# Performance work log

Hardware: AMD Instinct MI355X
Metric: run time of the kernel (lower is better)

## Reference

```python
"""One inference step (DEPTH layers) of a hybrid chunk-causal streaming encoder.

Layer (Hymba-style parallel head groups inside a Conformer macaron block):
  x = x + 1/2 * SwiGLU_1(RMSNorm(x))
  h = RMSNorm(x); z = h @ w_in            (single combined input projection)
      z -> [conv value | conv gate | q | k | v]
      conv group : GLU -> causal depthwise conv (31) -> LayerNorm(channels) -> swish
      attn group : GQA 8q/2kv heads, QK RMS-norm, partial rotary (first 16 of 64 dims),
                   chunk-window mask (own chunk + 2 previous chunks), learned per-head sinks
  x = x + concat(conv_out, attn_out) @ w_out   (single output projection)
  x = x + 1/2 * SwiGLU_2(RMSNorm(x))

Inputs:
  x_prompt    (BATCH, SEQ, D_MODEL)          first frames of new streams, positions 0..SEQ-1
  x_sample    (DEC_BATCH, DEC_SEQ, D_MODEL)  next frames, positions PAST_LEN..PAST_LEN+DEC_SEQ-1
  state_conv  (DEPTH, DEC_BATCH, CONV_WIDTH-1, CONV_CH)     last 30 GLU rows per stream
  cache_k_win (DEPTH, DEC_BATCH, WINDOW, N_KV_HEADS, HEAD_DIM) last 128 keys (normed, rotated)
  cache_v_win (DEPTH, DEC_BATCH, WINDOW, N_KV_HEADS, HEAD_DIM) last 128 values
  weights with a leading DEPTH axis.
Outputs (tuple):
  y_prompt          (BATCH, SEQ, D_MODEL)
  y_sample          (DEC_BATCH, DEC_SEQ, D_MODEL)
  conv_state_prompt (DEPTH, BATCH, CONV_WIDTH-1, CONV_CH)
  k_win_prompt      (DEPTH, BATCH, WINDOW, N_KV_HEADS, HEAD_DIM)
  v_win_prompt      (DEPTH, BATCH, WINDOW, N_KV_HEADS, HEAD_DIM)
  conv_state_sample (DEPTH, DEC_BATCH, CONV_WIDTH-1, CONV_CH)
  k_win_sample      (DEPTH, DEC_BATCH, WINDOW, N_KV_HEADS, HEAD_DIM)
  v_win_sample      (DEPTH, DEC_BATCH, WINDOW, N_KV_HEADS, HEAD_DIM)
"""
import jax, jax.numpy as jnp
from jax import lax

D_MODEL = 1024
BATCH = 4
SEQ = 8192
DEPTH = 1
DEC_BATCH = 32
DEC_SEQ = 16
PAST_LEN = 4096

CHUNK = 64
CONV_CH = 512
CONV_WIDTH = 31
N_HEADS = 8
N_KV_HEADS = 2
HEAD_DIM = 64
Q_PER_KV = N_HEADS // N_KV_HEADS
ATTN_WIDTH = N_HEADS * HEAD_DIM
KV_WIDTH = N_KV_HEADS * HEAD_DIM
MIX_WIDTH = CONV_CH + ATTN_WIDTH
IN_COLS = 2 * CONV_CH + ATTN_WIDTH + 2 * KV_WIDTH
SPLITS = [CONV_CH, 2 * CONV_CH, 2 * CONV_CH + ATTN_WIDTH, 2 * CONV_CH + ATTN_WIDTH + KV_WIDTH]
WINDOW = 128
WINDOW_CHUNKS = WINDOW // CHUNK
ROPE_DIM = HEAD_DIM // 4
ROPE_THETA = 500000.0
D_FF = 2816
EPS = 1e-6


def rms_norm(x, g):
    xf = x.astype(jnp.float32)
    y = xf * lax.rsqrt(jnp.mean(xf * xf, axis=-1, keepdims=True) + EPS)
    return (y * g.astype(jnp.float32)).astype(x.dtype)


def layer_norm(x, g, b):
    xf = x.astype(jnp.float32)
    mu = jnp.mean(xf, axis=-1, keepdims=True)
    xc = xf - mu
    y = xc * lax.rsqrt(jnp.mean(xc * xc, axis=-1, keepdims=True) + EPS)
    return (y * g.astype(jnp.float32) + b.astype(jnp.float32)).astype(x.dtype)


def swiglu_ffn(x, g, w_up, w_down):
    a, b = jnp.split(rms_norm(x, g) @ w_up, 2, axis=-1)
    return (jax.nn.silu(a) * b) @ w_down


def partial_rope(x, pos):
    half = ROPE_DIM // 2
    inv = jnp.power(jnp.float32(ROPE_THETA), -jnp.arange(half, dtype=jnp.float32) / half)
    ang = pos.astype(jnp.float32)[:, None] * inv[None, :]
    cos = jnp.cos(ang)[:, None, :]
    sin = jnp.sin(ang)[:, None, :]
    xf = x.astype(jnp.float32)
    x1, x2 = xf[..., :half], xf[..., half:ROPE_DIM]
    out = jnp.concatenate([x1 * cos - x2 * sin, x2 * cos + x1 * sin, xf[..., ROPE_DIM:]], axis=-1)
    return out.astype(x.dtype)


def sink_attend(q, k, v, key_valid, sinks):
    s = jnp.einsum('bnqhgd,bnkhd->bnhgqk', q, k, preferred_element_type=jnp.float32) * (HEAD_DIM ** -0.5)
    if key_valid is not None:
        s = jnp.where(key_valid[None, :, None, None, None, :], s, -jnp.inf)
    sink = jnp.broadcast_to(sinks.astype(jnp.float32).reshape(1, 1, N_KV_HEADS, Q_PER_KV, 1, 1), s.shape[:-1] + (1,))
    p = jax.nn.softmax(jnp.concatenate([s, sink], axis=-1), axis=-1)[..., :-1]
    return jnp.einsum('bnhgqk,bnkhd->bnqhgd', p.astype(v.dtype), v)


def banded_window_attention(q, k, v, sinks):
    B, T = q.shape[:2]
    n_c = T // CHUNK
    qb = q.reshape(B, n_c, CHUNK, N_KV_HEADS, Q_PER_KV, HEAD_DIM)

    def band(t):
        tc = t.reshape(B, n_c, CHUNK, N_KV_HEADS, HEAD_DIM)
        tp = jnp.pad(tc, ((0, 0), (WINDOW_CHUNKS, 0), (0, 0), (0, 0), (0, 0)))
        return jnp.concatenate([tp[:, j:j + n_c] for j in range(WINDOW_CHUNKS + 1)], axis=2)

    kb, vb = band(k), band(v)
    key_chunk = jnp.arange(n_c)[:, None] - WINDOW_CHUNKS + jnp.arange(WINDOW_CHUNKS + 1)[None, :]
    valid = jnp.repeat(key_chunk >= 0, CHUNK, axis=1)
    o = sink_attend(qb, kb, vb, valid, sinks)
    return o.reshape(B, T, ATTN_WIDTH)


def conv_tail(u_hist, w_dw, b_dw, g_cn, b_cn):
    y = lax.conv_general_dilated(u_hist, w_dw[:, None, :], window_strides=(1,), padding='VALID',
                                 dimension_numbers=('NWC', 'WIO', 'NWC'), feature_group_count=CONV_CH)
    return jax.nn.silu(layer_norm(y + b_dw, g_cn, b_cn))


def encoder_layer(x, pos, conv_prev, k_prev, v_prev, g_ff1, w_ff1_in, w_ff1_out, g_mix, w_in, g_q, g_k,
                  sinks, w_dw, b_dw, g_cn, b_cn, w_out, g_ff2, w_ff2_in, w_ff2_out):
    B, T, _ = x.shape
    x = x + 0.5 * swiglu_ffn(x, g_ff1, w_ff1_in, w_ff1_out)
    z = rms_norm(x, g_mix) @ w_in
    cv, cg, q, k, v = jnp.split(z, SPLITS, axis=-1)
    u = cv * jax.nn.sigmoid(cg)
    if conv_prev is None:
        conv_prev = jnp.zeros((B, CONV_WIDTH - 1, CONV_CH), u.dtype)
    u_hist = jnp.concatenate([conv_prev, u], axis=1)
    c_out = conv_tail(u_hist, w_dw, b_dw, g_cn, b_cn)
    new_conv = u_hist[:, -(CONV_WIDTH - 1):]
    q = partial_rope(rms_norm(q.reshape(B, T, N_HEADS, HEAD_DIM), g_q), pos)
    k = partial_rope(rms_norm(k.reshape(B, T, N_KV_HEADS, HEAD_DIM), g_k), pos)
    v = v.reshape(B, T, N_KV_HEADS, HEAD_DIM)
    if k_prev is None:
        a_out = banded_window_attention(q, k, v, sinks)
        k_all, v_all = k, v
    else:
        k_all = jnp.concatenate([k_prev, k], axis=1)
        v_all = jnp.concatenate([v_prev, v], axis=1)
        qs = q.reshape(B, 1, T, N_KV_HEADS, Q_PER_KV, HEAD_DIM)
        a_out = sink_attend(qs, k_all[:, None], v_all[:, None], None, sinks).reshape(B, T, ATTN_WIDTH)
    x = x + jnp.concatenate([c_out, a_out], axis=-1) @ w_out
    x = x + 0.5 * swiglu_ffn(x, g_ff2, w_ff2_in, w_ff2_out)
    return x, new_conv, k_all[:, -WINDOW:], v_all[:, -WINDOW:]


def setup_inputs(seed: int = 0) -> dict:
    key = jax.random.key(seed)
    ks = jax.random.split(key, 24)
    f32 = jnp.float32
    nrm = lambda k, shape, s: jax.random.normal(k, shape, f32) * s
    L = DEPTH
    return {
        "x_prompt": nrm(ks[0], (BATCH, SEQ, D_MODEL), 1.0),
        "x_sample": nrm(ks[1], (DEC_BATCH, DEC_SEQ, D_MODEL), 1.0),
        "state_conv": nrm(ks[2], (L, DEC_BATCH, CONV_WIDTH - 1, CONV_CH), 0.5),
        "cache_k_win": nrm(ks[3], (L, DEC_BATCH, WINDOW, N_KV_HEADS, HEAD_DIM), 1.0),
        "cache_v_win": nrm(ks[4], (L, DEC_BATCH, WINDOW, N_KV_HEADS, HEAD_DIM), 1.0),
        "g_ff1": 1.0 + nrm(ks[5], (L, D_MODEL), 0.02),
        "w_ff1_in": nrm(ks[6], (L, D_MODEL, 2 * D_FF), D_MODEL ** -0.5),
        "w_ff1_out": nrm(ks[7], (L, D_FF, D_MODEL), D_FF ** -0.5),
        "g_mix": 1.0 + nrm(ks[8], (L, D_MODEL), 0.02),
        "w_in": nrm(ks[9], (L, D_MODEL, IN_COLS), D_MODEL ** -0.5),
        "g_q": 1.0 + nrm(ks[10], (L, HEAD_DIM), 0.02),
        "g_k": 1.0 + nrm(ks[11], (L, HEAD_DIM), 0.02),
        "sinks": nrm(ks[12], (L, N_HEADS), 0.5),
        "w_dw": nrm(ks[13], (L, CONV_WIDTH, CONV_CH), CONV_WIDTH ** -0.5),
        "b_dw": nrm(ks[14], (L, CONV_CH), 0.02),
        "g_cn": 1.0 + nrm(ks[15], (L, CONV_CH), 0.02),
        "b_cn": nrm(ks[16], (L, CONV_CH), 0.02),
        "w_out": nrm(ks[17], (L, MIX_WIDTH, D_MODEL), MIX_WIDTH ** -0.5),
        "g_ff2": 1.0 + nrm(ks[18], (L, D_MODEL), 0.02),
        "w_ff2_in": nrm(ks[19], (L, D_MODEL, 2 * D_FF), D_MODEL ** -0.5),
        "w_ff2_out": nrm(ks[20], (L, D_FF, D_MODEL), D_FF ** -0.5),
    }


def reference(x_prompt, x_sample, state_conv, cache_k_win, cache_v_win, g_ff1, w_ff1_in, w_ff1_out,
              g_mix, w_in, g_q, g_k, sinks, w_dw, b_dw, g_cn, b_cn, w_out, g_ff2, w_ff2_in, w_ff2_out):
    pos_p = jnp.arange(x_prompt.shape[1], dtype=jnp.int32)
    pos_s = PAST_LEN + jnp.arange(x_sample.shape[1], dtype=jnp.int32)
    hp, hs = x_prompt, x_sample
    cp_l, kp_l, vp_l, cs_l, kss_l, vs_l = [], [], [], [], [], []
    for l in range(DEPTH):
        w = (g_ff1[l], w_ff1_in[l], w_ff1_out[l], g_mix[l], w_in[l], g_q[l], g_k[l], sinks[l], w_dw[l],
             b_dw[l], g_cn[l], b_cn[l], w_out[l], g_ff2[l], w_ff2_in[l], w_ff2_out[l])
        hp, cp, kp, vp = encoder_layer(hp, pos_p, None, None, None, *w)
        hs, cs, kss, vs = encoder_layer(hs, pos_s, state_conv[l], cache_k_win[l], cache_v_win[l], *w)
        cp_l.append(cp); kp_l.append(kp); vp_l.append(vp)
        cs_l.append(cs); kss_l.append(kss); vs_l.append(vs)
    conv_state_prompt = jnp.stack(cp_l)
    k_win_prompt = jnp.stack(kp_l)
    v_win_prompt = jnp.stack(vp_l)
    conv_state_sample = jnp.stack(cs_l)
    k_win_sample = jnp.stack(kss_l)
    v_win_sample = jnp.stack(vs_l)
    return (hp, hs, conv_state_prompt, k_win_prompt, v_win_prompt, conv_state_sample, k_win_sample, v_win_sample)
```

## Files before the change

kernel.hip:

```cpp
#include <hip/hip_runtime.h>
#include <cstdio>
#include <cstdint>
#include <cmath>

#define LAS __attribute__((address_space(3)))
typedef unsigned short bf16_t;
typedef short bf16x8 __attribute__((ext_vector_type(8)));
typedef float f32x4 __attribute__((ext_vector_type(4)));
typedef float f32x2 __attribute__((ext_vector_type(2)));
typedef unsigned u32x4 __attribute__((ext_vector_type(4)));
typedef unsigned u32x2 __attribute__((ext_vector_type(2)));
typedef int i32x4 __attribute__((ext_vector_type(4)));

constexpr int D = 1024, TP = 8192, NBP = 4, NBS = 32, TS = 16, MP = NBP * TP, MS = NBS * TS, M = MP + MS;
constexpr int FF = 2816, NUP = 2 * FF, NIN = 1792, CC = 512, HD = 64, PAST = 4096;
constexpr int CW = 31, HIST = CW - 1, WIN = 128;
constexpr int KSROWS = 160;
constexpr int USROWS = HIST + TS;
constexpr float EPS = 1e-6f;
constexpr float LOG2E = 1.4426950408889634f;
constexpr float QSCALE = 0.125f * LOG2E;

constexpr size_t O_YP = 0, O_YS = (size_t)MP * D, O_CSP = O_YS + (size_t)MS * D, O_KWP = O_CSP + (size_t)NBP * HIST * CC,
                 O_VWP = O_KWP + (size_t)NBP * WIN * 128, O_CSS = O_VWP + (size_t)NBP * WIN * 128, O_KWS = O_CSS + (size_t)NBS * HIST * CC,
                 O_VWS = O_KWS + (size_t)NBS * WIN * 128, O_END = O_VWS + (size_t)NBS * WIN * 128;

constexpr size_t al(size_t x) { return (x + 4095) & ~(size_t)4095; }
constexpr size_t WS_CTL = 0;
constexpr size_t WS_W1T = 1u << 20;
constexpr size_t WS_W2T = WS_W1T + al((size_t)NUP * D * 2);
constexpr size_t WS_WINT = WS_W2T + al((size_t)D * FF * 2);
constexpr size_t WS_WOT = WS_WINT + al((size_t)NIN * D * 2);
constexpr size_t WS_W3T = WS_WOT + al((size_t)D * D * 2);
constexpr size_t WS_W4T = WS_W3T + al((size_t)NUP * D * 2);
constexpr size_t WS_ROPE = WS_W4T + al((size_t)D * FF * 2);
constexpr size_t WS_SSQ0 = WS_ROPE + al((size_t)TP * 8 * 8);
constexpr size_t WS_SSQ1 = WS_SSQ0 + al((size_t)M * 16 * 4);
constexpr size_t WS_SSQ2 = WS_SSQ1 + al((size_t)M * 16 * 4);
constexpr size_t WS_KS = WS_SSQ2 + al((size_t)M * 16 * 4);
constexpr size_t WS_VTS = WS_KS + al((size_t)NBS * KSROWS * 128 * 2);
constexpr size_t WS_US = WS_VTS + al((size_t)NBS * 128 * KSROWS * 2);
constexpr size_t WS_AB = WS_US + al((size_t)NBS * USROWS * CC * 2);
constexpr size_t WS_X1 = WS_AB + al((size_t)M * D * 2);
constexpr size_t WS_ACT = WS_X1 + al((size_t)M * D * 4);
constexpr size_t WS_A8 = WS_X1;
constexpr size_t WS_W3Q = WS_A8 + al((size_t)M * D);
constexpr size_t WS_W1Q = WS_W3Q + al((size_t)NUP * D);
constexpr size_t WS_RS = WS_W1Q + al((size_t)NUP * D);
constexpr size_t WS_CS3 = WS_RS + al((size_t)M * 4);
constexpr size_t WS_CS1 = WS_CS3 + al((size_t)NUP * 4);
static_assert(WS_CS1 + (size_t)NUP * 4 <= WS_ACT, "int8 operands fit in the f32 scratch");
constexpr size_t WS_END = WS_ACT + al((size_t)M * FF * 2);
constexpr size_t WS_UP = WS_ACT;
constexpr size_t WS_Q = WS_UP + al((size_t)MP * CC * 2);
constexpr size_t WS_KP = WS_Q + al((size_t)M * 512 * 2);
constexpr size_t WS_VTP = WS_KP + al((size_t)MP * 128 * 2);
constexpr size_t WS_MIX = WS_VTP + al((size_t)MP * 128 * 2);
static_assert(WS_MIX + (size_t)M * D * 2 <= WS_END, "overlay fits");

constexpr int LDS_BYTES = 155648;
constexpr int SSQ_LDS_OFF = 131072;

__device__ __forceinline__ unsigned cvt_pk_bf16(float lo, float hi) { unsigned r; asm volatile("v_cvt_pk_bf16_f32 %0, %1, %2" : "=v"(r) : "v"(lo), "v"(hi)); return r; }
__device__ __forceinline__ float bf2f(bf16_t h) { return __uint_as_float((unsigned)h << 16); }
__device__ __forceinline__ bf16_t f2bf(float f) { return (bf16_t)(cvt_pk_bf16(f, 0.f) & 0xffffu); }
__device__ __forceinline__ float silu_f(float a) { return a * __builtin_amdgcn_rcpf(1.0f + __builtin_amdgcn_exp2f(-a * LOG2E)); }
__device__ __forceinline__ float sigmoid_f(float a) { return __builtin_amdgcn_rcpf(1.0f + __builtin_amdgcn_exp2f(-a * LOG2E)); }
__device__ __forceinline__ float sum_rows4(float x) {
    float a = x, b = x;
    asm volatile("s_nop 1\n\tv_permlane16_swap_b32 %0, %1" : "+v"(a), "+v"(b));
    float t = a + b; a = t; b = t;
    asm volatile("s_nop 1\n\tv_permlane32_swap_b32 %0, %1" : "+v"(a), "+v"(b));
    return a + b;
}
__device__ __forceinline__ float max_rows4(float x) {
    float a = x, b = x;
    asm volatile("s_nop 1\n\tv_permlane16_swap_b32 %0, %1" : "+v"(a), "+v"(b));
    float t = fmaxf(a, b); a = t; b = t;
    asm volatile("s_nop 1\n\tv_permlane32_swap_b32 %0, %1" : "+v"(a), "+v"(b));
    return fmaxf(a, b);
}
__device__ __forceinline__ float dpp_max8(float v) {
    v = fmaxf(v, __builtin_bit_cast(float, __builtin_amdgcn_update_dpp(0, __builtin_bit_cast(int, v), 0xB1, 0xF, 0xF, true)));
    v = fmaxf(v, __builtin_bit_cast(float, __builtin_amdgcn_update_dpp(0, __builtin_bit_cast(int, v), 0x4E, 0xF, 0xF, true)));
    v = fmaxf(v, __builtin_bit_cast(float, __builtin_amdgcn_update_dpp(0, __builtin_bit_cast(int, v), 0x141, 0xF, 0xF, true)));
    return v;
}
__device__ __forceinline__ float dpp_max16(float v) {
    v = dpp_max8(v);
    return fmaxf(v, __builtin_bit_cast(float, __builtin_amdgcn_update_dpp(0, __builtin_bit_cast(int, v), 0x140, 0xF, 0xF, true)));
}
__device__ __forceinline__ float dpp_row_sum(float v) {
    v += __builtin_bit_cast(float, __builtin_amdgcn_update_dpp(0, __builtin_bit_cast(int, v), 0xB1, 0xF, 0xF, true));
    v += __builtin_bit_cast(float, __builtin_amdgcn_update_dpp(0, __builtin_bit_cast(int, v), 0x4E, 0xF, 0xF, true));
    v += __builtin_bit_cast(float, __builtin_amdgcn_update_dpp(0, __builtin_bit_cast(int, v), 0x124, 0xF, 0xF, true));
    v += __builtin_bit_cast(float, __builtin_amdgcn_update_dpp(0, __builtin_bit_cast(int, v), 0x128, 0xF, 0xF, true));
    return v;
}
__device__ __forceinline__ void wave_sum2(float& a, float& b) {
    a = dpp_row_sum(a); b = dpp_row_sum(b);
    a = sum_rows4(a); b = sum_rows4(b);
}
__device__ __forceinline__ float row_rstd(const float* ssq, int r) {
    const f32x4* p = (const f32x4*)(ssq + (size_t)r * 16);
    const f32x4 a = p[0], b = p[1], c = p[2], d = p[3];
    const f32x4 s = (a + b) + (c + d);
    return rsqrtf(((s.x + s.y) + (s.z + s.w)) * (1.0f / D) + EPS);
}

__device__ __forceinline__ int lane_now() { int l; asm volatile("v_mbcnt_lo_u32_b32 %0, -1, 0\n\tv_mbcnt_hi_u32_b32 %0, -1, %0" : "=v"(l)); return l; }
namespace pg8 {
constexpr int BM = 256, BK = 64, HALF = 128, HTB = HALF * BK * 2, STAGE_BYTES = 8 * HTB, NXCD = 8, WGM = 8;
__host__ __device__ __forceinline__ int lds_byte(int r, int c) { const int st = (r >> 4) * 2 + (c >> 5), rr = r & 15, cc = c & 31, ob = rr * 64 + cc * 2; return st * 1024 + (ob ^ (((ob >> 9) & 1) << 5)); }
__host__ __device__ __forceinline__ void stage_rc(int b, int& R, int& C) { const int st = b / 1024, sb = b % 1024, swz = sb ^ (((sb >> 9) & 1) << 5); R = (st >> 1) * 16 + swz / 64; C = (st & 1) * 32 + (swz % 64) / 2; }
__host__ __device__ __forceinline__ int perm32(int rho) { const int n = rho >> 4, i = rho & 15; return 8 * (i >> 2) + 4 * n + (i & 3); }

struct Unit { int pm, pn; };
struct Gemm { const bf16_t* A; const bf16_t* Bt; int M, N, K; };

struct StaticOrder {
    int nM, nN, nwg, G, c, wgm;
    __host__ __device__ void init(int M_, int N_, int G_, int c_, int wgm_ = WGM) { nM = M_ / BM; nN = N_ / BM; nwg = nM * nN; G = G_; c = c_; wgm = wgm_; }
    __host__ __device__ bool next(int i, Unit& u) const {
        const long L = (long)i * G + c; if (L >= nwg) return false;
        int wgid = (int)L; { const int q = nwg / NXCD, r = nwg % NXCD, xcd = wgid % NXCD, off = wgid / NXCD; wgid = (xcd < r ? xcd * (q + 1) : r * (q + 1) + (xcd - r) * q) + off; }
        const int nig = wgm * nN, gid = wgid / nig, fm = gid * wgm, gsz = (nM - fm) < wgm ? (nM - fm) : wgm;
        u.pm = fm + ((wgid % nig) % gsz); u.pn = (wgid % nig) / gsz; return true;
    }
    __device__ __forceinline__ void a_ready(const Unit&) const {}
    __device__ __forceinline__ void done(const Unit&) const {}
};

__device__ __forceinline__ f32x4 mma16(bf16x8 b, bf16x8 a, f32x4 c) { return __builtin_amdgcn_mfma_f32_16x16x32_bf16(b, a, c, 0, 0, 0); }
__device__ __forceinline__ i32x4 mma16(bf16x8 b, bf16x8 a, i32x4 c) { return __builtin_amdgcn_mfma_i32_16x16x64_i8(__builtin_bit_cast(i32x4, b), __builtin_bit_cast(i32x4, a), c, 0, 0, 0); }
template <bool I8> struct AccT { typedef f32x4 type; };
template <> struct AccT<true> { typedef i32x4 type; };
template <class Epi, class Sched, bool ALIGN_EPI, bool SP2, bool I8 = false>
__device__ __forceinline__ void gemm_phase(LAS unsigned char* lds, const Gemm g, const Sched& S, const Epi& E, int wave_) {
    static_assert(ALIGN_EPI && SP2, "only the aligned-epilogue, two-MFMA-cluster schedule is kept");
    const int tid = wave_ * 64 + lane_now();
    const int wid = wave_, lane = tid & 63, wr = wid >> 2, wc = wid & 3, fr = lane & 15, fq = lane >> 4;
    const int K = g.K, nt = K / BK;
    unsigned voffA, voffB;
    { int R, C; stage_rc(tid * 16, R, C); const int Rb = Epi::PERM ? ((R & ~31) + perm32(R & 31)) : R; voffA = (unsigned)(R * K + C) * 2u; voffB = (unsigned)(Rb * K + C) * 2u; }
    const __amdgpu_buffer_rsrc_t srdA = __builtin_amdgcn_make_buffer_rsrc((void*)g.A, (short)0, -1, 0x00020000);
    const __amdgpu_buffer_rsrc_t srdB = __builtin_amdgcn_make_buffer_rsrc((void*)g.Bt, (short)0, -1, 0x00020000);
    const unsigned kstep = BK * 2u, hstep = (unsigned)HALF * (unsigned)K * 2u, tstep = 2u * hstep, pstep = 64u * (unsigned)K * 2u;
    const unsigned ldsb = (unsigned)(size_t)lds + (unsigned)wid * 1024u;
    const int aoff = lds_byte(wr * 64 + fr, fq * 8), boff = lds_byte(wc * 32 + fr, fq * 8);
#define PG8_SA(b, h) (((b) * 2 + (h)) * HTB)
#define PG8_SB(b, h) ((4 + (b) * 2 + (h)) * HTB)
#define PG8_STAGE(bufoff, srd, soff, voff) do { _Pragma("unroll") for (int _i = 0; _i < 2; ++_i) \
        asm volatile("s_add_u32 m0, %0, %4\n\ts_nop 0\n\tbuffer_load_dwordx4 %1, %2, %3 offen lds" :: "s"(ldsb), "v"(voff), "s"(srd), "s"((soff) + _i * pstep), "n"((bufoff) + _i * 8192) : "m0", "scc", "memory"); } while (0)
#define PG8_STA(b, h, soff) PG8_STAGE(PG8_SA(b, h), srdA, soff, voffA)
#define PG8_STB(b, h, soff) PG8_STAGE(PG8_SB(b, h), srdB, soff, voffB)
#define PG8_LDA(dst, b, h) do { _Pragma("unroll") for (int m = 0; m < 4; ++m) _Pragma("unroll") for (int k = 0; k < 2; ++k) dst[m][k] = *(const LAS bf16x8*)(lds + PG8_SA(b, h) + aoff + m * 2048 + k * 1024); } while (0)
#define PG8_LDB(dst, b, h) do { _Pragma("unroll") for (int n = 0; n < 2; ++n) _Pragma("unroll") for (int k = 0; k < 2; ++k) dst[n][k] = *(const LAS bf16x8*)(lds + PG8_SB(b, h) + boff + n * 2048 + k * 1024); } while (0)
#define PG8_MMA(ai, bj, At, Bt) do { __builtin_amdgcn_s_setprio(1); _Pragma("unroll") for (int m = 0; m < 4; ++m) _Pragma("unroll") for (int n = 0; n < 2; ++n) _Pragma("unroll") for (int k = 0; k < 2; ++k) \
        acc[ai][bj][m][n] = mma16(Bt[n][k], At[m][k], acc[ai][bj][m][n]); __builtin_amdgcn_s_setprio(0); } while (0)
#define PG8_MMAZ(ai, bj, At, Bt) do { __builtin_amdgcn_s_setprio(1); _Pragma("unroll") for (int m = 0; m < 4; ++m) _Pragma("unroll") for (int n = 0; n < 2; ++n) { \
        acc[ai][bj][m][n] = mma16(Bt[n][0], At[m][0], acc_t{}); acc[ai][bj][m][n] = mma16(Bt[n][1], At[m][1], acc[ai][bj][m][n]); } __builtin_amdgcn_s_setprio(0); } while (0)
#define PG8_WAIT_V(n) asm volatile("s_waitcnt vmcnt(%0)" :: "n"(n) : "memory")
#define PG8_WAIT_L(n) asm volatile("s_waitcnt lgkmcnt(" #n ")" ::: "memory")
#define PG8_BAR __builtin_amdgcn_s_barrier()
#define PG8_SCHED __builtin_amdgcn_sched_barrier(0)
#ifndef PG8_RELAX
#define PG8_RELAX 1
#endif
#define PG8_WAIT_R(relaxed, nst) do { if (relaxed) PG8_WAIT_V(8 + PG8_RELAX * (nst)); else PG8_WAIT_V(8); } while (0)
#define PG8_TRIP(first, relaxed, nst) do { \
            PG8_LDB(B0, 0, 0); PG8_LDB(B1, 0, 1); PG8_SCHED; PG8_LDA(At, 0, 0); if (!(first)) PG8_STA(1, 1, a1 + hstep); \
            PG8_WAIT_R(relaxed, nst); PG8_WAIT_L(0); PG8_BAR; PG8_MMA(0, 0, At, B0); PG8_MMA(0, 1, At, B1); PG8_BAR; PG8_SCHED; \
            PG8_LDA(At, 0, 1); PG8_STB(0, 0, b2); PG8_STB(0, 1, b2 + hstep); PG8_STA(0, 0, a2); \
            PG8_WAIT_R(relaxed, nst); PG8_WAIT_L(0); PG8_BAR; PG8_MMA(1, 0, At, B0); PG8_MMA(1, 1, At, B1); PG8_BAR; PG8_SCHED; \
            PG8_LDB(B0, 1, 0); PG8_LDB(B1, 1, 1); PG8_SCHED; PG8_LDA(At, 1, 0); PG8_STA(0, 1, a2 + hstep); \
            PG8_WAIT_R(relaxed, nst); PG8_WAIT_L(0); PG8_BAR; PG8_MMA(0, 0, At, B0); PG8_MMA(0, 1, At, B1); PG8_BAR; PG8_SCHED; \
            PG8_LDA(At, 1, 1); PG8_STB(1, 0, b3); PG8_STB(1, 1, b3 + hstep); PG8_STA(1, 0, a3); \
            PG8_WAIT_V(8); PG8_WAIT_L(0); PG8_BAR; PG8_MMA(1, 0, At, B0); PG8_MMA(1, 1, At, B1); PG8_BAR; PG8_SCHED; } while (0)
    constexpr bool EARLY = Epi::NST > 0;
    Unit cur, nxt; int ui = 0;
    if (!S.next(0, cur)) return;
    typedef typename AccT<I8>::type acc_t;
    acc_t acc[2][2][4][2];
    bf16x8 At[4][2], B0[2][2], B1[2][2];
    unsigned cA = (unsigned)cur.pm * tstep, cB = (unsigned)cur.pn * tstep;
    S.a_ready(cur);
    PG8_STB(0, 0, cB); PG8_STB(0, 1, cB + hstep); PG8_STA(0, 0, cA); PG8_STA(0, 1, cA + hstep);
    if (wr == 1) PG8_BAR;
    PG8_WAIT_V(2); PG8_BAR;
    PG8_STB(1, 0, cB + kstep); PG8_STA(1, 0, cA + kstep); PG8_STB(1, 1, cB + hstep + kstep);
    if constexpr (EARLY) { PG8_STA(1, 1, cA + hstep + kstep); PG8_WAIT_V(8); } else { PG8_WAIT_V(6); }
    PG8_BAR;
#pragma unroll
    for (int a = 0; a < 2; ++a)
#pragma unroll
        for (int b = 0; b < 2; ++b)
#pragma unroll
            for (int m = 0; m < 4; ++m)
#pragma unroll
                for (int n = 0; n < 2; ++n) acc[a][b][m][n] = acc_t{};
    for (;;) {
        const bool has_next = S.next(ui + 1, nxt);
        const unsigned nA = has_next ? (unsigned)nxt.pm * tstep : cA, nB = has_next ? (unsigned)nxt.pn * tstep : cB;
        for (int t = 0; t < nt; t += 2) {
            const bool last = (t == nt - 2), first = EARLY && (t == 0), relaxed = first && ui > 0;
            const unsigned a1 = cA + (unsigned)(t + 1) * kstep;
            const unsigned a2 = last ? nA : cA + (unsigned)(t + 2) * kstep, b2 = last ? nB : cB + (unsigned)(t + 2) * kstep;
            const unsigned a3 = a2 + kstep, b3 = b2 + kstep;
            if (last && has_next) S.a_ready(nxt);
            if (last) E.prefetch(cur, wid, lane, lds);
            PG8_TRIP(first, relaxed, Epi::NST);
        }
        if constexpr (EARLY) PG8_STA(1, 1, nA + kstep + hstep);
        if (wr == 0) PG8_BAR;
        E(acc, cur, wr, wc, fr, fq); S.done(cur);
        if (!has_next) break;
#pragma unroll
        for (int a = 0; a < 2; ++a)
#pragma unroll
            for (int b = 0; b < 2; ++b)
#pragma unroll
                for (int m = 0; m < 4; ++m)
#pragma unroll
                    for (int n = 0; n < 2; ++n) acc[a][b][m][n] = acc_t{};
        cur = nxt; cA = nA; cB = nB; ++ui;
        if (wr == 1) PG8_BAR;
    }
    PG8_WAIT_V(0);
    PG8_BAR;
#undef PG8_SA
#undef PG8_SB
#undef PG8_STAGE
#undef PG8_STA
#undef PG8_STB
#undef PG8_LDA
#undef PG8_LDB
#undef PG8_MMA
#undef PG8_MMAZ
#undef PG8_TRIP
#undef PG8_WAIT_R
#undef PG8_WAIT_V
#undef PG8_WAIT_L
#undef PG8_BAR
#undef PG8_SCHED
}
}

typedef const f32x4 (&AccRef)[2][2][4][2];
#define EPI_BIG_CALL() \
    __device__ __forceinline__ void operator()(AccRef acc, const pg8::Unit& u, int wr, int wc, int fr, int fq) const { \
        { const int l_ = lane_now(); fr = l_ & 15; fq = (l_ >> 4) & 3; }     \
        const int row0 = u.pm * 256 + wr * 64 + fr; \
        _Pragma("unroll") for (int gq = 0; gq < 8 / PF; ++gq) { \
            Pre p[PF]; \
            asm volatile("" ::: "memory"); \
            _Pragma("unroll") for (int i = 0; i < PF; ++i) { const int rg = gq * PF + i; p[i] = pre_big(row0 + (rg >> 2) * 128 + (rg & 3) * 16, u.pn, wc, fq); }     \
            asm volatile("" ::: "memory"); \
            _Pragma("unroll") for (int i = 0; i < PF; ++i) { const int rg = gq * PF + i; \
                rows(acc[rg >> 2][0][rg & 3][0], acc[rg >> 2][0][rg & 3][1], acc[rg >> 2][1][rg & 3][0], acc[rg >> 2][1][rg & 3][1], row0 + (rg >> 2) * 128 + (rg & 3) * 16, u.pn, wc, fq, p[i]); } } \
    }
__device__ __forceinline__ f32x4 ssq_quarter(const float* ssq, int r, int fq) { return *(const f32x4*)(ssq + (size_t)r * 16 + 4 * fq); }
__device__ __forceinline__ float rstd_from(const f32x4& q) {
    float s = (q.x + q.y) + (q.z + q.w);
    s = sum_rows4(s);
    return rsqrtf(s * (1.0f / D) + EPS);
}

__device__ __forceinline__ void ssq_prefetch(const float* ssq, int pm, int wid, int lane, LAS unsigned char* lds) {
    asm volatile("" : "+v"(lane));
#pragma unroll
    for (int i = 0; i < 2; ++i)
        __builtin_amdgcn_global_load_lds((const unsigned*)(ssq + ((size_t)pm * 256 + wid * 32 + i * 16) * 16 + lane * 4), (LAS unsigned*)(lds + SSQ_LDS_OFF + (wid * 32 + i * 16) * 64), 16, 0, 0);
}
struct EpiSwiglu {
    static constexpr bool PERM = true; static constexpr int PF = 8; static constexpr int NST = 8;
    bf16_t* O; const float* ssq; LAS unsigned char* lds;
    struct Pre { f32x4 q; };
    __device__ __forceinline__ Pre pre(int r, int pn, int wc, int fq) const { Pre p; p.q = ssq_quarter(ssq, r, fq); return p; }
    __device__ __forceinline__ Pre pre_big(int r, int pn, int wc, int fq) const { Pre p; p.q = *(const LAS f32x4*)(lds + SSQ_LDS_OFF + (r & 255) * 64 + fq * 16); return p; }
    __device__ __forceinline__ void prefetch(const pg8::Unit& u, int wid, int lane, LAS unsigned char* l) const { ssq_prefetch(ssq, u.pm, wid, lane, l); }
    __device__ __forceinline__ void rows(const f32x4& c00, const f32x4& c01, const f32x4& c10, const f32x4& c11, int r, int pn, int wc, int fq, const Pre& p) const {
        const float rs = rstd_from(p.q);
        float o[8];
#pragma unroll
        for (int j = 0; j < 4; ++j) { o[j] = silu_f(c00[j] * rs) * (c10[j] * rs); o[4 + j] = silu_f(c01[j] * rs) * (c11[j] * rs); }
        u32x4 w; w.x = cvt_pk_bf16(o[0], o[1]); w.y = cvt_pk_bf16(o[2], o[3]); w.z = cvt_pk_bf16(o[4], o[5]); w.w = cvt_pk_bf16(o[6], o[7]);
        { bf16_t* dst_ = O + (size_t)r * FF + pn * 128 + wc * 32 + 8 * fq;
          asm volatile("global_store_dwordx4 %0, %1, off sc1\n\ts_nop 1" :: "v"(dst_), "v"(w) : "memory"); }
    }
    EPI_BIG_CALL()
};

struct EpiSwigluI8 {
    static constexpr bool PERM = true; static constexpr int NST = 8;
    bf16_t* O; const float* rs; const float* cs; LAS unsigned char* lds;
    struct Pre { float sa; };
    __device__ __forceinline__ Pre pre(int r, int pn, int wc, int fq) const { Pre p; p.sa = rs[r]; return p; }
    __device__ __forceinline__ void prefetch(const pg8::Unit& u, int wid, int lane, LAS unsigned char* l) const {
        asm volatile("" : "+v"(lane));
        if (wid == 0) __builtin_amdgcn_global_load_lds((const unsigned*)(rs + (size_t)u.pm * 256 + lane * 4), (LAS unsigned*)(l + SSQ_LDS_OFF), 16, 0, 0);
        if (wid == 1) __builtin_amdgcn_global_load_lds((const unsigned*)(cs + (size_t)u.pn * 256 + lane * 4), (LAS unsigned*)(l + SSQ_LDS_OFF + 1024), 16, 0, 0);
    }
    __device__ __forceinline__ void emit(const f32x4& c00, const f32x4& c01, const f32x4& c10, const f32x4& c11, float sa, const f32x4& w00, const f32x4& w01, const f32x4& w10, const f32x4& w11,
                                         int r, int pn, int wc, int fq) const {
        float o[8];
#pragma unroll
        for (int j = 0; j < 4; ++j) { o[j] = silu_f(c00[j] * (sa * w00[j])) * (c10[j] * (sa * w10[j])); o[4 + j] = silu_f(c01[j] * (sa * w01[j])) * (c11[j] * (sa * w11[j])); }
        u32x4 w; w.x = cvt_pk_bf16(o[0], o[1]); w.y = cvt_pk_bf16(o[2], o[3]); w.z = cvt_pk_bf16(o[4], o[5]); w.w = cvt_pk_bf16(o[6], o[7]);
        { bf16_t* dst_ = O + (size_t)r * FF + pn * 128 + wc * 32 + 8 * fq;
          asm volatile("global_store_dwordx4 %0, %1, off sc1\n\ts_nop 1" :: "v"(dst_), "v"(w) : "memory"); }
    }
    __device__ __forceinline__ void rows(const f32x4& c00, const f32x4& c01, const f32x4& c10, const f32x4& c11, int r, int pn, int wc, int fq, const Pre& p) const {
        const float* cp = cs + (size_t)pn * 256 + wc * 32 + 8 * fq;
        emit(c00, c01, c10, c11, p.sa, *(const f32x4*)cp, *(const f32x4*)(cp + 4), *(const f32x4*)(cp + 128), *(const f32x4*)(cp + 132), r, pn, wc, fq);
    }
    template <class AccTy> __device__ __forceinline__ void operator()(const AccTy (&acc)[2][2][4][2], const pg8::Unit& u, int wr, int wc, int fr, int fq) const {
        { const int l_ = lane_now(); fr = l_ & 15; fq = (l_ >> 4) & 3; }
        const int row0 = u.pm * 256 + wr * 64 + fr;
        LAS const float* lr = (LAS const float*)(lds + SSQ_LDS_OFF); LAS const float* lc = lr + 256 + wc * 32 + 8 * fq;
        const f32x4 w00 = *(LAS const f32x4*)lc, w01 = *(LAS const f32x4*)(lc + 4), w10 = *(LAS const f32x4*)(lc + 128), w11 = *(LAS const f32x4*)(lc + 132);
        f32x2 NW[4], WW[4];
        NW[0] = (f32x2){w00[0], w00[1]} * (-LOG2E); NW[1] = (f32x2){w00[2], w00[3]} * (-LOG2E); NW[2] = (f32x2){w01[0], w01[1]} * (-LOG2E); NW[3] = (f32x2){w01[2], w01[3]} * (-LOG2E);
        WW[0] = (f32x2){w00[0], w00[1]} * (f32x2){w10[0], w10[1]}; WW[1] = (f32x2){w00[2], w00[3]} * (f32x2){w10[2], w10[3]};
        WW[2] = (f32x2){w01[0], w01[1]} * (f32x2){w11[0], w11[1]}; WW[3] = (f32x2){w01[2], w01[3]} * (f32x2){w11[2], w11[3]};
#pragma unroll
        for (int rg = 0; rg < 8; ++rg) {
            const int ai = rg >> 2, m = rg & 3, r = row0 + ai * 128 + m * 16;
            const float sa = lr[r & 255], inv = __builtin_amdgcn_rcpf(sa);
            unsigned pk[4];
#pragma unroll
            for (int p = 0; p < 4; ++p) {
                const AccTy& cg = acc[ai][0][m][p >> 1]; const AccTy& cu = acc[ai][1][m][p >> 1]; const int j = (p & 1) * 2;
                const f32x2 G = (f32x2){(float)cg[j], (float)cg[j + 1]} * sa, U = (f32x2){(float)cu[j], (float)cu[j + 1]};
                const f32x2 T = G * NW[p];
                f32x2 E; E.x = __builtin_amdgcn_exp2f(T.x); E.y = __builtin_amdgcn_exp2f(T.y);
                const f32x2 Dn = E * inv + inv;
                f32x2 R; R.x = __builtin_amdgcn_rcpf(Dn.x); R.y = __builtin_amdgcn_rcpf(Dn.y);
                const f32x2 O = ((G * U) * WW[p]) * R;
                pk[p] = cvt_pk_bf16(O.x, O.y);
            }
            u32x4 w; w.x = pk[0]; w.y = pk[1]; w.z = pk[2]; w.w = pk[3];
            { bf16_t* dst_ = O_at(r, u.pn, wc, fq);
              asm volatile("global_store_dwordx4 %0, %1, off sc1\n\ts_nop 1" :: "v"(dst_), "v"(w) : "memory"); }
        }
    }
    __device__ __forceinline__ bf16_t* O_at(int r, int pn, int wc, int fq) const { return O + (size_t)r * FF + pn * 128 + wc * 32 + 8 * fq; }
};

template <int MODE> struct EpiResid {
    static constexpr bool PERM = true; static constexpr int PF = (MODE == 0) ? 2 : 4;
    static constexpr int NST = (MODE == 2) ? 16 : (MODE == 1) ? 12 : 6;
    const float* resP; const float* resS;
    float* out; bf16_t* xb; float* ssq; float scale;
    struct Pre { f32x4 r00, r01, r10, r11; u32x4 a, b; };
    __device__ __forceinline__ Pre pre(int r, int pn, int wc, int fq) const {
        Pre p; const size_t off = (size_t)r * D + pn * 256 + wc * 32 + 8 * fq;
        if (MODE == 0) { const float* rbase = (r >= MP) ? resS - (size_t)MP * D : resP;
            p.r00 = *(const f32x4*)(rbase + off); p.r01 = *(const f32x4*)(rbase + off + 4); p.r10 = *(const f32x4*)(rbase + off + 128); p.r11 = *(const f32x4*)(rbase + off + 132); }
        else { p.a = *(const u32x4*)(xb + off); p.b = *(const u32x4*)(xb + off + 128); }
        return p;
    }
    __device__ __forceinline__ Pre pre_big(int r, int pn, int wc, int fq) const { return pre(r, pn, wc, fq); }
    __device__ __forceinline__ void prefetch(const pg8::Unit&, int, int, LAS unsigned char*) const {}
    __device__ __forceinline__ void rows(const f32x4& c00, const f32x4& c01, const f32x4& c10, const f32x4& c11, int r, int pn, int wc, int fq, const Pre& p) const {
        const size_t off = (size_t)r * D + pn * 256 + wc * 32 + 8 * fq;
        f32x4 r00, r01, r10, r11;
        if (MODE == 0) { r00 = p.r00; r01 = p.r01; r10 = p.r10; r11 = p.r11; }
        else {
            const u32x4 a = p.a, b = p.b;
            r00 = (f32x4){__uint_as_float(a.x << 16), __uint_as_float(a.x & 0xffff0000u), __uint_as_float(a.y << 16), __uint_as_float(a.y & 0xffff0000u)};
            r01 = (f32x4){__uint_as_float(a.z << 16), __uint_as_float(a.z & 0xffff0000u), __uint_as_float(a.w << 16), __uint_as_float(a.w & 0xffff0000u)};
            r10 = (f32x4){__uint_as_float(b.x << 16), __uint_as_float(b.x & 0xffff0000u), __uint_as_float(b.y << 16), __uint_as_float(b.y & 0xffff0000u)};
            r11 = (f32x4){__uint_as_float(b.z << 16), __uint_as_float(b.z & 0xffff0000u), __uint_as_float(b.w << 16), __uint_as_float(b.w & 0xffff0000u)};
        }
        const f32x4 y00 = r00 + c00 * scale, y01 = r01 + c01 * scale, y10 = r10 + c10 * scale, y11 = r11 + c11 * scale;
        if (MODE == 2) {
            __builtin_nontemporal_store(y00, (f32x4*)(out + off)); __builtin_nontemporal_store(y01, (f32x4*)(out + off + 4)); __builtin_nontemporal_store(y10, (f32x4*)(out + off + 128)); __builtin_nontemporal_store(y11, (f32x4*)(out + off + 132));
        } else {
            u32x4 w0, w1;
            w0.x = cvt_pk_bf16(y00[0], y00[1]); w0.y = cvt_pk_bf16(y00[2], y00[3]); w0.z = cvt_pk_bf16(y01[0], y01[1]); w0.w = cvt_pk_bf16(y01[2], y01[3]);
            w1.x = cvt_pk_bf16(y10[0], y10[1]); w1.y = cvt_pk_bf16(y10[2], y10[3]); w1.z = cvt_pk_bf16(y11[0], y11[1]); w1.w = cvt_pk_bf16(y11[2], y11[3]);
            *(u32x4*)(xb + off) = w0; *(u32x4*)(xb + off + 128) = w1;
            float ss = (y00[0] * y00[0] + y00[1] * y00[1]) + (y00[2] * y00[2] + y00[3] * y00[3]) + (y01[0] * y01[0] + y01[1] * y01[1]) + (y01[2] * y01[2] + y01[3] * y01[3])
                     + (y10[0] * y10[0] + y10[1] * y10[1]) + (y10[2] * y10[2] + y10[3] * y10[3]) + (y11[0] * y11[0] + y11[1] * y11[1]) + (y11[2] * y11[2] + y11[3] * y11[3]);
            ss = sum_rows4(ss);
            if (fq == 0) ssq[(size_t)r * 16 + pn * 4 + wc] = ss;
        }
    }
    EPI_BIG_CALL()
};

struct EpiInProj {
    static constexpr bool PERM = true; static constexpr int PF = 1; static constexpr int NST = 0;
    unsigned char* ws; const float* gq; const float* gk; float* out; LAS unsigned char* lds;
    struct Pre { f32x4 q; };
    __device__ __forceinline__ Pre pre(int r, int pn, int wc, int fq) const { Pre p; p.q = ssq_quarter((const float*)(ws + WS_SSQ1), r, fq); return p; }
    __device__ __forceinline__ Pre pre_big(int r, int pn, int wc, int fq) const { Pre p; p.q = *(const LAS f32x4*)(lds + SSQ_LDS_OFF + (r & 255) * 64 + fq * 16); return p; }
    __device__ __forceinline__ void prefetch(const pg8::Unit& u, int wid, int lane, LAS unsigned char* l) const { ssq_prefetch((const float*)(ws + WS_SSQ1), u.pm, wid, lane, l); }
    __device__ __forceinline__ void rows(const f32x4& c00, const f32x4& c01, const f32x4& c10, const f32x4& c11, int r, int pn, int wc, int fq, const Pre& p) const {
        const bool sample = r >= MP;
        int b, t, pos;
        if (sample) { const int rr = r - MP; b = rr >> 4; t = rr & 15; pos = PAST + t; } else { b = r >> 13; t = r & (TP - 1); pos = t; }
        const float rs = rstd_from(p.q);
        if (pn < 4) {
            const int ch0 = pn * 128 + wc * 32 + 8 * fq;
            float o[8];
#pragma unroll
            for (int j = 0; j < 4; ++j) { o[j] = (c00[j] * rs) * sigmoid_f(c10[j] * rs); o[4 + j] = (c01[j] * rs) * sigmoid_f(c11[j] * rs); }
            u32x4 w; w.x = cvt_pk_bf16(o[0], o[1]); w.y = cvt_pk_bf16(o[2], o[3]); w.z = cvt_pk_bf16(o[4], o[5]); w.w = cvt_pk_bf16(o[6], o[7]);
            bf16_t* ud = sample ? (bf16_t*)(ws + WS_US) + ((size_t)(b * USROWS + HIST + t)) * CC + ch0 : (bf16_t*)(ws + WS_UP) + (size_t)r * CC + ch0;
            *(u32x4*)ud = w;
            float* dst = nullptr;
            if (sample) dst = out + O_CSS + ((size_t)(b * HIST + (HIST - TS) + t)) * CC + ch0;
            else if (t >= TP - HIST) dst = out + O_CSP + ((size_t)(b * HIST + (t - (TP - HIST)))) * CC + ch0;
            if (dst) { *(f32x4*)dst = (f32x4){o[0], o[1], o[2], o[3]}; *(f32x4*)(dst + 4) = (f32x4){o[4], o[5], o[6], o[7]}; }
        } else if (pn < 6 || wc < 2) {
            const bool isq = pn < 6;
            const int h = isq ? (pn - 4) * 4 + wc : wc;
            const float* gg = isq ? gq : gk;
            const f32x4 g00 = *(const f32x4*)(gg + 8 * fq), g01 = *(const f32x4*)(gg + 8 * fq + 4), g10 = *(const f32x4*)(gg + 32 + 8 * fq), g11 = *(const f32x4*)(gg + 32 + 8 * fq + 4);
            const float osc = isq ? QSCALE : 1.0f;
            f32x4 v00 = c00 * rs, v01 = c01 * rs, v10 = c10 * rs, v11 = c11 * rs;
            float ss = (v00[0] * v00[0] + v00[1] * v00[1]) + (v00[2] * v00[2] + v00[3] * v00[3]) + (v01[0] * v01[0] + v01[1] * v01[1]) + (v01[2] * v01[2] + v01[3] * v01[3])
                     + (v10[0] * v10[0] + v10[1] * v10[1]) + (v10[2] * v10[2] + v10[3] * v10[3]) + (v11[0] * v11[0] + v11[1] * v11[1]) + (v11[2] * v11[2] + v11[3] * v11[3]);
            ss = sum_rows4(ss);
            const float hn = rsqrtf(ss * (1.0f / HD) + EPS);
            v00 = v00 * hn * g00; v01 = v01 * hn * g01; v10 = v10 * hn * g10; v11 = v11 * hn * g11;
            f32x4 p0, p1;
#pragma unroll
            for (int j = 0; j < 4; ++j) { p0[j] = __shfl_xor(v00[j], 16); p1[j] = __shfl_xor(v01[j], 16);     }
            if (fq < 2) {
                const f32x2* rp = (const f32x2*)(ws + WS_ROPE) + (size_t)pos * 8;
                const float sg = (fq == 0) ? -1.0f : 1.0f;
#pragma unroll
                for (int j = 0; j < 4; ++j) {
                    const f32x2 cs0 = rp[j], cs1 = rp[4 + j];
                    v00[j] = v00[j] * cs0.x + sg * p0[j] * cs0.y;
                    v01[j] = v01[j] * cs1.x + sg * p1[j] * cs1.y;
                }
            }
            u32x4 w0, w1;
            w0.x = cvt_pk_bf16(v00[0] * osc, v00[1] * osc); w0.y = cvt_pk_bf16(v00[2] * osc, v00[3] * osc); w0.z = cvt_pk_bf16(v01[0] * osc, v01[1] * osc); w0.w = cvt_pk_bf16(v01[2] * osc, v01[3] * osc);
            w1.x = cvt_pk_bf16(v10[0] * osc, v10[1] * osc); w1.y = cvt_pk_bf16(v10[2] * osc, v10[3] * osc); w1.z = cvt_pk_bf16(v11[0] * osc, v11[1] * osc); w1.w = cvt_pk_bf16(v11[2] * osc, v11[3] * osc);
            if (isq) {
                bf16_t* dst = (bf16_t*)(ws + WS_Q) + (size_t)r * 512 + h * 64 + 8 * fq;
                *(u32x4*)dst = w0; *(u32x4*)(dst + 32) = w1;
            } else {
                bf16_t* dst = sample ? (bf16_t*)(ws + WS_KS) + ((size_t)(b * KSROWS + WIN + t)) * 128 + h * 64 + 8 * fq : (bf16_t*)(ws + WS_KP) + (size_t)r * 128 + h * 64 + 8 * fq;
                *(u32x4*)dst = w0; *(u32x4*)(dst + 32) = w1;
                float* od = nullptr;
                if (sample) od = out + O_KWS + ((size_t)((b * WIN + (WIN - TS) + t) * 2 + h)) * 64 + 8 * fq;
                else if (t >= TP - WIN) od = out + O_KWP + ((size_t)((b * WIN + (t - (TP - WIN))) * 2 + h)) * 64 + 8 * fq;
                if (od) { *(f32x4*)od = v00; *(f32x4*)(od + 4) = v01; *(f32x4*)(od + 32) = v10; *(f32x4*)(od + 36) = v11; }
            }
        } else {
            const int kh = wc - 2;
            const f32x4 v00 = c00 * rs, v01 = c01 * rs, v10 = c10 * rs, v11 = c11 * rs;
            bf16_t* vt; size_t vs;
            if (sample) { vt = (bf16_t*)(ws + WS_VTS) + ((size_t)((b * 2 + kh) * 64)) * KSROWS + WIN + t; vs = KSROWS; }
            else { vt = (bf16_t*)(ws + WS_VTP) + ((size_t)((b * 2 + kh) * (TP / 64) + (t >> 6))) * 4096 + (t & 63); vs = 64; }
#pragma unroll
            for (int j = 0; j < 4; ++j) {
                vt[(size_t)(8 * fq + j) * vs] = f2bf(v00[j]); vt[(size_t)(8 * fq + 4 + j) * vs] = f2bf(v01[j]);
                vt[(size_t)(32 + 8 * fq + j) * vs] = f2bf(v10[j]); vt[(size_t)(32 + 8 * fq + 4 + j) * vs] = f2bf(v11[j]);
            }
            float* od = nullptr;
            if (sample) od = out + O_VWS + ((size_t)((b * WIN + (WIN - TS) + t) * 2 + kh)) * 64 + 8 * fq;
            else if (t >= TP - WIN) od = out + O_VWP + ((size_t)((b * WIN + (t - (TP - WIN))) * 2 + kh)) * 64 + 8 * fq;
            if (od) { *(f32x4*)od = v00; *(f32x4*)(od + 4) = v01; *(f32x4*)(od + 32) = v10; *(f32x4*)(od + 36) = v11; }
        }
    }
    EPI_BIG_CALL()
};

template <int KS, int MT, bool I8, class Epi>
__device__ __forceinline__ void small_gemm(const bf16_t* A, const bf16_t* Bt, int N, int K, const Epi& E, LAS unsigned char* lds, int bid, int G, int wave, int lane, int wpc_in = 0) {
    constexpr int MTN = MS / (16 * MT);
    const int NT = MTN * (N / 256) * 4, NI = NT * KS, wpc = wpc_in ? wpc_in : (NI + G - 1) / G, nb = K / 64;
    asm volatile("" : "+v"(lane));
    const int fr = lane & 15, g = lane >> 4;
    for (int i0 = 0; i0 < wpc; i0 += 8) {
        const int i = i0 + wave, item = bid * wpc + i;
        const bool active = (i < wpc) && (item < NI);
        const int t = active ? item / KS : 0, ksl = item % KS;
        const int mt = t % MTN, nq = t / MTN, pn = nq >> 2, wc = nq & 3;
        const int r = MP + mt * (16 * MT) + fr;
        typedef typename pg8::AccT<I8>::type acc_t;
        acc_t acc[MT][2][2];
#pragma unroll
        for (int mi = 0; mi < MT; ++mi)
#pragma unroll
            for (int bj = 0; bj < 2; ++bj)
#pragma unroll
                for (int n = 0; n < 2; ++n) acc[mi][bj][n] = acc_t{};
        if (active) {
            const int b0 = (nb * ksl) / KS, b1 = (nb * (ksl + 1)) / KS;
            const bf16_t* ap = A + (size_t)r * K + g * 8;
            const bf16_t* bp = Bt + (size_t)(pn * 256 + wc * 32 + 8 * (fr >> 2) + (fr & 3)) * K + g * 8;
            bf16x8 afA[2][MT], bfA[2][2][2], afB[2][MT], bfB[2][2][2];
#define SG_LOAD(af, bf, kb) do { const int k0_ = (kb) * 64; _Pragma("unroll") for (int s_ = 0; s_ < 2; ++s_) { \
            _Pragma("unroll") for (int mi = 0; mi < MT; ++mi) af[s_][mi] = *(const bf16x8*)(ap + (size_t)(16 * mi) * K + k0_ + s_ * 32); \
            _Pragma("unroll") for (int bj = 0; bj < 2; ++bj) _Pragma("unroll") for (int n = 0; n < 2; ++n) bf[s_][bj][n] = *(const bf16x8*)(bp + (size_t)(4 * n + 128 * bj) * K + k0_ + s_ * 32); } } while (0)
#define SG_MMA(af, bf) do { _Pragma("unroll") for (int s_ = 0; s_ < 2; ++s_) _Pragma("unroll") for (int bj = 0; bj < 2; ++bj) _Pragma("unroll") for (int n = 0; n < 2; ++n) { \
            _Pragma("unroll") for (int mi = 0; mi < MT; ++mi) acc[mi][bj][n] = pg8::mma16(bf[s_][bj][n], af[s_][mi], acc[mi][bj][n]); } } while (0)
            SG_LOAD(afA, bfA, b0);
            for (int kb = b0; kb < b1; kb += 2) {
                const int kb1 = (kb + 1 < b1) ? kb + 1 : b1 - 1, kb2 = (kb + 2 < b1) ? kb + 2 : b1 - 1;
                __builtin_amdgcn_sched_barrier(0);
                SG_LOAD(afB, bfB, kb1);
                __builtin_amdgcn_sched_barrier(0);
                SG_MMA(afA, bfA);
                __builtin_amdgcn_sched_barrier(0);
                SG_LOAD(afA, bfA, kb2);
                __builtin_amdgcn_sched_barrier(0);
                if (kb + 1 < b1) SG_MMA(afB, bfB);
            }
#undef SG_LOAD
#undef SG_MMA
        }
        if constexpr (KS > 1) {
            static_assert(KS == 1 || KS == 8, "KS: 1 or 8 (all eight waves of the workgroup on one tile)");
            LAS acc_t* red = (LAS acc_t*)lds;
            if (ksl != 0) {
#pragma unroll
                for (int mi = 0; mi < MT; ++mi)
#pragma unroll
                    for (int bj = 0; bj < 2; ++bj)
#pragma unroll
                        for (int n = 0; n < 2; ++n) red[(ksl - 1) * (MT * 256) + ((mi * 2 + bj) * 2 + n) * 64 + lane] = acc[mi][bj][n];
            }
            __syncthreads();
            if (ksl == 0) {
#pragma unroll
                for (int q = 0; q < KS - 1; ++q)
#pragma unroll
                    for (int mi = 0; mi < MT; ++mi)
#pragma unroll
                        for (int bj = 0; bj < 2; ++bj)
#pragma unroll
                            for (int n = 0; n < 2; ++n) acc[mi][bj][n] += red[q * (MT * 256) + ((mi * 2 + bj) * 2 + n) * 64 + lane];
            }
            __syncthreads();
        }
        if (active && ksl == 0) {
#pragma unroll
            for (int mi = 0; mi < MT; ++mi) { const typename Epi::Pre p = E.pre(r + 16 * mi, pn, wc, g);
                E.rows(__builtin_convertvector(acc[mi][0][0], f32x4), __builtin_convertvector(acc[mi][0][1], f32x4), __builtin_convertvector(acc[mi][1][0], f32x4), __builtin_convertvector(acc[mi][1][1], f32x4), r + 16 * mi, pn, wc, g, p); }
        }
    }
}

struct TItem { const float* W; const float* g; bf16_t* WT; int Nsrc, srccol0, K, destrow0, k0; };
__device__ __forceinline__ void p0_tload(const TItem& t, float (&v)[32], int lane) {
#pragma unroll
    for (int i = 0; i < 32; ++i) { const int kk = 2 * i + (lane >> 5); v[i] = t.W[(size_t)(t.k0 + kk) * t.Nsrc + t.srccol0 + (lane & 31)]; }
}
__device__ __forceinline__ void p0_tfinish(const TItem& t, const float (&v)[32], LAS float* scr, int lane) {
#pragma unroll
    for (int i = 0; i < 32; ++i) { const int kk = 2 * i + (lane >> 5); scr[kk * 33 + (lane & 31)] = v[i]; }
    asm volatile("s_waitcnt lgkmcnt(0)" ::: "memory");
    const int c = lane & 7;
    f32x4 g0 = (f32x4){1.f, 1.f, 1.f, 1.f}, g1 = g0;
    if (t.g) { g0 = *(const f32x4*)(t.g + t.k0 + 8 * c); g1 = *(const f32x4*)(t.g + t.k0 + 8 * c + 4); }
#pragma unroll
    for (int j = 0; j < 4; ++j) { const int n = (lane >> 3) + 8 * j; const LAS float* sp = scr + (8 * c) * 33 + n;
        u32x4 o; o.x = cvt_pk_bf16(sp[0 * 33] * g0.x, sp[1 * 33] * g0.y); o.y = cvt_pk_bf16(sp[2 * 33] * g0.z, sp[3 * 33] * g0.w); o.z = cvt_pk_bf16(sp[4 * 33] * g1.x, sp[5 * 33] * g1.y); o.w = cvt_pk_bf16(sp[6 * 33] * g1.z, sp[7 * 33] * g1.w);
        *(u32x4*)(t.WT + (size_t)(t.destrow0 + n) * t.K + t.k0 + 8 * c) = o; }
    asm volatile("s_waitcnt lgkmcnt(0)" ::: "memory");
}
__device__ __forceinline__ int src_up(int nb) { const int pn = nb >> 3, p0 = (nb & 7) * 32, bj = p0 >> 7; return bj * FF + pn * 128 + (p0 & 127); }
__device__ __forceinline__ int src_in(int nb) {
    const int pn = nb >> 3, p0 = (nb & 7) * 32, bj = p0 >> 7, wc = (p0 & 127) >> 5;
    if (pn < 4) return bj * CC + pn * 128 + wc * 32;
    if (pn < 6) return 1024 + ((pn - 4) * 4 + wc) * 64 + bj * 32;
    return (wc < 2) ? 1536 + wc * 64 + bj * 32 : 1664 + (wc - 2) * 64 + bj * 32;
}

struct Args { const float* in[21]; float* out; unsigned char* ws; float inv[8]; };
typedef const __attribute__((address_space(4))) Args& ArgsRef;
__device__ __forceinline__ const __attribute__((address_space(4))) Args* args_now() {
#if defined(__HIP_DEVICE_COMPILE__)
    auto p = (const __attribute__((address_space(4))) Args*)__builtin_amdgcn_kernarg_segment_ptr(); asm volatile("" : "+s"(p)); return p;
#else
    return nullptr;
#endif
}

constexpr int I_UP = (D / 64) * (NUP / 32), I_DN = (FF / 64) * (D / 32), I_IN = (D / 64) * (NIN / 32), I_O = (D / 64) * (D / 32);
constexpr int NITEMS = 2 * I_UP + 2 * I_DN + I_IN + I_O;
constexpr int NITEMS_EARLY = I_UP + I_DN + I_IN + I_O;
__device__ __forceinline__ TItem p0_decode(ArgsRef a, int it) {
    unsigned char* ws = a.ws; int r = it < NITEMS ? it : NITEMS - 1; TItem t;
    if (r < I_UP) { const int nblk = NUP / 32, kb = r / nblk, nb = r % nblk; t = TItem{a.in[6], a.in[5], (bf16_t*)(ws + WS_W1T), NUP, src_up(nb), D, nb * 32, kb * 64}; return t; } r -= I_UP;
    if (r < I_DN) { const int nblk = D / 32, kb = r / nblk, nb = r % nblk; t = TItem{a.in[7], nullptr, (bf16_t*)(ws + WS_W2T), D, nb * 32, FF, nb * 32, kb * 64}; return t; } r -= I_DN;
    if (r < I_IN) { const int nblk = NIN / 32, kb = r / nblk, nb = r % nblk; t = TItem{a.in[9], a.in[8], (bf16_t*)(ws + WS_WINT), NIN, src_in(nb), D, nb * 32, kb * 64}; return t; } r -= I_IN;
    if (r < I_O) { const int nblk = D / 32, kb = r / nblk, nb = r % nblk; t = TItem{a.in[17], nullptr, (bf16_t*)(ws + WS_WOT), D, nb * 32, D, nb * 32, kb * 64}; return t; } r -= I_O;
    if (r < I_UP) { const int nblk = NUP / 32, kb = r / nblk, nb = r % nblk; t = TItem{a.in[19], a.in[18], (bf16_t*)(ws + WS_W3T), NUP, src_up(nb), D, nb * 32, kb * 64}; return t; } r -= I_UP;
    { const int nblk = D / 32, kb = r / nblk, nb = r % nblk; t = TItem{a.in[20], nullptr, (bf16_t*)(ws + WS_W4T), D, nb * 32, FF, nb * 32, kb * 64}; return t; }
}
__device__ __forceinline__ void weights_convert(ArgsRef a, LAS unsigned char* lds, int it0, int it1, int gw, int NGW, int wave, int lane) {
    LAS float* scr = (LAS float*)(lds + wave * 16896);
    for (int it = it0 + gw; it < it1; it += 2 * NGW) {
        const TItem t0 = p0_decode(a, it), t1 = p0_decode(a, it + NGW < it1 ? it + NGW : it);
        float v0[32], v1[32];
        p0_tload(t0, v0, lane); p0_tload(t1, v1, lane);
        p0_tfinish(t0, v0, scr, lane);
        if (it + NGW < it1) p0_tfinish(t1, v1, scr + 64 * 33, lane);
    }
}


__device__ __forceinline__ void w8_strip(const float* W, const float* g, signed char* Wq, float* cs, int nb, LAS unsigned char* lds, int wave, int lane) {
    LAS float* scr = (LAS float*)(lds + wave * 16896);
    LAS float* red = (LAS float*)(lds + 139264);
    const int src0 = src_up(nb), k0 = 128 * wave, c = lane & 7;
    TItem t0{W, nullptr, nullptr, NUP, src0, D, 0, k0}, t1{W, nullptr, nullptr, NUP, src0, D, 0, k0 + 64};
    float v0[32], v1[32];
    p0_tload(t0, v0, lane); p0_tload(t1, v1, lane);
#pragma unroll
    for (int i = 0; i < 32; ++i) { const int kk = 2 * i + (lane >> 5); scr[kk * 33 + (lane & 31)] = v0[i]; scr[64 * 33 + kk * 33 + (lane & 31)] = v1[i]; }
    asm volatile("s_waitcnt lgkmcnt(0)" ::: "memory");
    float val[2][4][8]; float mx[4];
#pragma unroll
    for (int h = 0; h < 2; ++h) { const f32x4 ga = *(const f32x4*)(g + k0 + 64 * h + 8 * c), gb = *(const f32x4*)(g + k0 + 64 * h + 8 * c + 4);
#pragma unroll
        for (int j = 0; j < 4; ++j) { const LAS float* sp = scr + h * (64 * 33) + (8 * c) * 33 + (lane >> 3) + 8 * j;
#pragma unroll
            for (int i = 0; i < 8; ++i) val[h][j][i] = sp[i * 33] * (i < 4 ? ga[i] : gb[i - 4]); } }
#pragma unroll
    for (int j = 0; j < 4; ++j) { float m = 0.f;
#pragma unroll
        for (int h = 0; h < 2; ++h)
#pragma unroll
            for (int i = 0; i < 8; ++i) m = fmaxf(m, fabsf(val[h][j][i]));
        m = dpp_max8(m);
        mx[j] = m; }
    if (c == 0) {
#pragma unroll
        for (int j = 0; j < 4; ++j) red[wave * 32 + (lane >> 3) + 8 * j] = mx[j]; }
    __syncthreads();
#pragma unroll
    for (int j = 0; j < 4; ++j) { float m = 0.f;
#pragma unroll
        for (int w = 0; w < 8; ++w) m = fmaxf(m, red[w * 32 + (lane >> 3) + 8 * j]);
        mx[j] = m; }
#pragma unroll
    for (int j = 0; j < 4; ++j) { const int n = (lane >> 3) + 8 * j; const float inv = mx[j] > 0.f ? 127.0f / mx[j] : 0.f;
        if (wave == 0 && c == 0) cs[nb * 32 + n] = mx[j] > 0.f ? mx[j] * (1.0f / 127.0f) : 1.0f;
#pragma unroll
        for (int h = 0; h < 2; ++h) { unsigned lo = 0u, hi = 0u;
#pragma unroll
            for (int i = 0; i < 4; ++i) { lo |= ((unsigned)(int)rintf(val[h][j][i] * inv) & 0xffu) << (8 * i); hi |= ((unsigned)(int)rintf(val[h][j][4 + i] * inv) & 0xffu) << (8 * i); }
            *(u32x2*)(Wq + (size_t)(nb * 32 + n) * D + k0 + 64 * h + 8 * c) = (u32x2){lo, hi}; } }
    __syncthreads();
}
template <int NR> __device__ __forceinline__ void q8_rows(unsigned char* ws, const float* ssq, int m0, int lane) {
    const bf16_t* AB = (const bf16_t*)(ws + WS_AB); signed char* A8 = (signed char*)(ws + WS_A8); float* RS = (float*)(ws + WS_RS);
    u32x4 xa[NR], xb[NR]; float sq[NR];
#pragma unroll
    for (int q = 0; q < NR; ++q) { const bf16_t* row = AB + (size_t)(m0 + q) * D; xa[q] = *(const u32x4*)(row + 8 * lane); xb[q] = *(const u32x4*)(row + 512 + 8 * lane); sq[q] = lane < 16 ? ssq[(size_t)(m0 + q) * 16 + lane] : 0.f; }
#pragma unroll
    for (int q = 0; q < NR; ++q) {
        float s = dpp_row_sum(sq[q]); s = __builtin_bit_cast(float, __builtin_amdgcn_readfirstlane(__builtin_bit_cast(int, s)));
        const float rstd = rsqrtf(s * (1.0f / D) + EPS);
        float v[16];
#pragma unroll
        for (int i = 0; i < 4; ++i) { const unsigned a = xa[q][i], b = xb[q][i];
            v[2 * i] = __uint_as_float(a << 16) * rstd; v[2 * i + 1] = __uint_as_float(a & 0xffff0000u) * rstd; v[8 + 2 * i] = __uint_as_float(b << 16) * rstd; v[8 + 2 * i + 1] = __uint_as_float(b & 0xffff0000u) * rstd; }
        float m = 0.f;
#pragma unroll
        for (int i = 0; i < 16; ++i) m = fmaxf(m, fabsf(v[i]));
        m = dpp_max16(m); m = max_rows4(m);
        const float inv = m > 0.f ? 127.0f / m : 0.f;
        unsigned p[4];
#pragma unroll
        for (int i = 0; i < 4; ++i) { unsigned w = 0u;
#pragma unroll
            for (int e = 0; e < 4; ++e) w |= ((unsigned)(int)rintf(v[4 * i + e] * inv) & 0xffu) << (8 * e);
            p[i] = w; }
        signed char* orow = A8 + (size_t)(m0 + q) * D;
        *(u32x2*)(orow + 8 * lane) = (u32x2){p[0], p[1]}; *(u32x2*)(orow + 512 + 8 * lane) = (u32x2){p[2], p[3]};
        if (lane == 0) RS[m0 + q] = m > 0.f ? m * (1.0f / 127.0f) : 1.0f;
    }
}
template <int NR> __device__ __forceinline__ void x_rows(ArgsRef a, int m0, int lane) {
    bf16_t* AB = (bf16_t*)(a.ws + WS_AB); float* ssq0 = (float*)(a.ws + WS_SSQ0);
    f32x4 v[NR][4];
#pragma unroll
    for (int q = 0; q < NR; ++q) { const int m = m0 + q;
        const float* xrow = (m < MP) ? a.in[0] + (size_t)m * D : a.in[1] + (size_t)(m - MP) * D;
        const f32x4* xr = (const f32x4*)xrow + lane;
#pragma unroll
        for (int j = 0; j < 4; ++j) v[q][j] = xr[64 * j]; }
    float t[NR + 1];
#pragma unroll
    for (int q = 0; q < NR; ++q) { float s = 0.f;
#pragma unroll
        for (int j = 0; j < 4; ++j) s += (v[q][j].x * v[q][j].x + v[q][j].y * v[q][j].y) + (v[q][j].z * v[q][j].z + v[q][j].w * v[q][j].w);
        t[q] = s; }
    t[NR] = 0.f;
#pragma unroll
    for (int q = 0; q < NR; q += 2) wave_sum2(t[q], t[q + 1]);
#pragma unroll
    for (int q = 0; q < NR; ++q) { const int m = m0 + q;
        u32x2* o8 = (u32x2*)(AB + (size_t)m * D) + lane;
#pragma unroll
        for (int j = 0; j < 4; ++j) { u32x2 w; w.x = cvt_pk_bf16(v[q][j].x, v[q][j].y); w.y = cvt_pk_bf16(v[q][j].z, v[q][j].w); o8[64 * j] = w; }
        if (lane < 16) ssq0[(size_t)m * 16 + lane] = (lane == 0) ? t[q] : 0.f; }
}

template <int NR> __device__ __forceinline__ void xq8_rows(ArgsRef a, int m0, int lane) {
    signed char* A8 = (signed char*)(a.ws + WS_A8); float* RS = (float*)(a.ws + WS_RS);
    f32x4 v[NR][4];
#pragma unroll
    for (int q = 0; q < NR; ++q) { const int m = m0 + q;
        const float* xrow = (m < MP) ? a.in[0] + (size_t)m * D : a.in[1] + (size_t)(m - MP) * D;
        const f32x4* xr = (const f32x4*)xrow + lane;
#pragma unroll
        for (int j = 0; j < 4; ++j) v[q][j] = xr[64 * j]; }
    float t[NR + 1], mxv[NR + 1];
#pragma unroll
    for (int q = 0; q < NR; ++q) { float s = 0.f, m = 0.f;
#pragma unroll
        for (int j = 0; j < 4; ++j) { s += (v[q][j].x * v[q][j].x + v[q][j].y * v[q][j].y) + (v[q][j].z * v[q][j].z + v[q][j].w * v[q][j].w);
            m = fmaxf(fmaxf(m, fmaxf(fabsf(v[q][j].x), fabsf(v[q][j].y))), fmaxf(fabsf(v[q][j].z), fabsf(v[q][j].w))); }
        t[q] = s; mxv[q] = m; }
    t[NR] = 0.f;
#pragma unroll
    for (int q = 0; q < NR; q += 2) wave_sum2(t[q], t[q + 1]);
#pragma unroll
    for (int q = 0; q < NR; ++q) { const int m = m0 + q;
        float mx = mxv[q]; mx = dpp_max16(mx); mx = max_rows4(mx);
        const float rstd = rsqrtf(t[q] * (1.0f / D) + EPS), inv = mx > 0.f ? 127.0f / mx : 0.f;
        unsigned* o4 = (unsigned*)(A8 + (size_t)m * D) + lane;
#pragma unroll
        for (int j = 0; j < 4; ++j) { const f32x4 x4 = v[q][j];
            o4[64 * j] = ((unsigned)(int)rintf(x4.x * inv) & 0xffu) | (((unsigned)(int)rintf(x4.y * inv) & 0xffu) << 8) | (((unsigned)(int)rintf(x4.z * inv) & 0xffu) << 16) | (((unsigned)(int)rintf(x4.w * inv) & 0xffu) << 24); }
        if (lane == 0) RS[m] = mx > 0.f ? mx * rstd * (1.0f / 127.0f) : 1.0f; }
}

__device__ __forceinline__ void p0_prologue(ArgsRef a, LAS unsigned char* lds, int wave_) {
    const int tid = wave_ * 64 + lane_now();
    const int lane = tid & 63, wave = tid >> 6;
    const int gw = blockIdx.x * 8 + wave, NGW = gridDim.x * 8;
    unsigned char* ws = a.ws;
    for (int nb = blockIdx.x; nb < NUP / 32; nb += gridDim.x) w8_strip(a.in[6], a.in[5], (signed char*)(ws + WS_W1Q), (float*)(ws + WS_CS1), nb, lds, wave, lane);
    { const int nsw = (NUP / 32) * 8, gwr = gw >= nsw ? gw - nsw : gw + NGW - nsw;
      weights_convert(a, lds, I_UP, NITEMS_EARLY, NGW > nsw ? gwr : gw, NGW, wave, lane); }
    for (int m0 = gw * 8; m0 < MP; m0 += NGW * 8) xq8_rows<8>(a, m0, lane);
    for (int m = MP + gw; m < M; m += NGW) xq8_rows<1>(a, m, lane);
    const int gt = blockIdx.x * 512 + tid, NGT = gridDim.x * 512;
    f32x2* rope = (f32x2*)(ws + WS_ROPE);
    for (int i = gt; i < TP * 8; i += NGT) {
        const int pos = i >> 3, k = i & 7;
        const float ang = (float)pos * a.inv[k];
        const double rev = (double)ang * 0.15915494309189535;
        const float fr = (float)(rev - rint(rev));
        rope[i] = (f32x2){__builtin_amdgcn_cosf(fr), __builtin_amdgcn_sinf(fr)};
    }
    bf16_t* KS = (bf16_t*)(ws + WS_KS); bf16_t* VTS = (bf16_t*)(ws + WS_VTS); bf16_t* US = (bf16_t*)(ws + WS_US);
    for (int i = gt; i < NBS * WIN * 128; i += NGT) {
        const int c = i & 127, row = (i >> 7) & (WIN - 1), b = i >> 14;
        const float kv = a.in[3][i], vv = a.in[4][i];
        KS[((size_t)(b * KSROWS + row)) * 128 + c] = f2bf(kv);
        VTS[((size_t)(b * 128 + c)) * KSROWS + row] = f2bf(vv);
        if (row >= TS) { a.out[O_KWS + ((size_t)(b * WIN + row - TS)) * 128 + c] = kv; a.out[O_VWS + ((size_t)(b * WIN + row - TS)) * 128 + c] = vv; }
    }
    for (int i = gt; i < NBS * 128 * 16; i += NGT) { const int k = i & 15, rowd = i >> 4; VTS[(size_t)rowd * KSROWS + WIN + TS + k] = 0; }
    for (int i = gt; i < NBS * HIST * CC; i += NGT) {
        const int c = i & (CC - 1), row = (i >> 9) % HIST, b = (i >> 9) / HIST;
        const float uv = a.in[2][i];
        US[((size_t)(b * USROWS + row)) * CC + c] = f2bf(uv);
        if (row >= TS) a.out[O_CSS + ((size_t)(b * HIST + row - TS)) * CC + c] = uv;
    }
}

constexpr int ATT_VT_OFF = 192 * 128, ATT_VT_STRIDE = 400, ATT_BUF = ATT_VT_OFF + 64 * ATT_VT_STRIDE;
constexpr int ATT_UNITS_P = NBP * (TP / 64) * 2, ATT_UNITS = ATT_UNITS_P + NBS * 2;
constexpr int CONV_UNITS = MP / 16 + NBS;

struct AttUnit { const bf16_t* kb; const bf16_t* vt; int nkt; bool sample; };
__device__ __forceinline__ AttUnit att_decode(unsigned char* ws, int unit) {
    AttUnit u;
    if (unit < ATT_UNITS_P) { const int kh = unit & 1, c = (unit >> 1) & 127, b = unit >> 8, cs = c >= 2 ? c - 2 : 0;
        u.nkt = (c - cs + 1) * 4; u.sample = false;
        u.kb = (const bf16_t*)(ws + WS_KP) + ((size_t)(b * TP + cs * 64)) * 128 + kh * 64;
        u.vt = (const bf16_t*)(ws + WS_VTP) + ((size_t)((b * 2 + kh) * (TP / 64) + cs)) * 4096; }
    else { const int p = unit - ATT_UNITS_P, b = p >> 1, kh = p & 1;
        u.nkt = 9; u.sample = true;
        u.kb = (const bf16_t*)(ws + WS_KS) + ((size_t)(b * KSROWS)) * 128 + kh * 64;
        u.vt = (const bf16_t*)(ws + WS_VTS) + ((size_t)((b * 2 + kh) * 64)) * KSROWS; }
    return u;
}
__device__ __forceinline__ void att_stage_load(const AttUnit& u, int tid, u32x4 (&kp)[3], u32x4 (&vp)[3]) {
    const int nk = u.nkt * 16;
#pragma unroll
    for (int i = 0; i < 3; ++i) {
        const int p = tid + 512 * i; int row = p >> 3; const int ch = p & 7; row = row < nk ? row : nk - 1;
        kp[i] = *(const u32x4*)(u.kb + (size_t)row * 128 + ch * 8);
        if (u.sample) { int pp = p < 1280 ? p : 1279; const int d = pp / 20, q = pp - d * 20; vp[i] = *(const u32x4*)(u.vt + (size_t)d * KSROWS + q * 8); }
        else { const int jmax = (u.nkt >> 2) - 1, j = i < jmax ? i : jmax; vp[i] = *(const u32x4*)(u.vt + (size_t)j * 4096 + (p & 511) * 8); }
    }
}
__device__ __forceinline__ void att_stage_write(const AttUnit& u, int tid, LAS unsigned char* buf, const u32x4 (&kp)[3], const u32x4 (&vp)[3]) {
    const int nk = u.nkt * 16;
#pragma unroll
    for (int i = 0; i < 3; ++i) {
        const int p = tid + 512 * i; int row = p >> 3; const int ch = p & 7; row = row < nk ? row : nk - 1;
        *(LAS u32x4*)(buf + row * 128 + ((ch ^ ((row >> 1) & 7)) << 4)) = kp[i];
        if (u.sample) { int pp = p < 1280 ? p : 1279; const int d = pp / 20, q = pp - d * 20; *(LAS u32x4*)(buf + ATT_VT_OFF + d * ATT_VT_STRIDE + q * 16) = vp[i]; }
        else { const int jmax = (u.nkt >> 2) - 1, j = i < jmax ? i : jmax; const int d = (p & 511) >> 3, q = p & 7; *(LAS u32x4*)(buf + ATT_VT_OFF + d * ATT_VT_STRIDE + j * 128 + q * 16) = vp[i]; }
    }
}
__device__ __forceinline__ void attn_compute(const bf16x8 (&qf)[2][2], LAS const unsigned char* buf, int nkt, float sink0, float sink1, bf16_t* o0, bf16_t* o1, int lane) {
    const int fr = lane & 15, g = lane >> 4;
    f32x4 S[2][12];
    const float NEG = -INFINITY;
#pragma unroll
    for (int kt = 0; kt < 12; ++kt) {
        const int ktc = kt < nkt ? kt : nkt - 1, row = ktc * 16 + fr, sw = (row >> 1) & 7;
        const bf16x8 k0 = *(LAS const bf16x8*)(buf + row * 128 + ((g ^ sw) << 4)), k1 = *(LAS const bf16x8*)(buf + row * 128 + (((g + 4) ^ sw) << 4));
        const bool ok = kt < nkt;
#pragma unroll
        for (int qt = 0; qt < 2; ++qt) {
            f32x4 c = (f32x4){0.f, 0.f, 0.f, 0.f};
            c = __builtin_amdgcn_mfma_f32_16x16x32_bf16(k0, qf[qt][0], c, 0, 0, 0);
            c = __builtin_amdgcn_mfma_f32_16x16x32_bf16(k1, qf[qt][1], c, 0, 0, 0);
            S[qt][kt] = ok ? c : (f32x4){NEG, NEG, NEG, NEG};
        }
    }
    bf16x8 pf[2][6]; float linv[2];
#pragma unroll
    for (int qt = 0; qt < 2; ++qt) {
        const float sink = qt ? sink1 : sink0;
        float mx = sink;
#pragma unroll
        for (int kt = 0; kt < 12; ++kt) mx = fmaxf(mx, fmaxf(fmaxf(S[qt][kt][0], S[qt][kt][1]), fmaxf(S[qt][kt][2], S[qt][kt][3])));
        mx = max_rows4(mx);
        float l = 0.f;
#pragma unroll
        for (int kt = 0; kt < 12; ++kt) {
#pragma unroll
            for (int j = 0; j < 4; ++j) { const float p = __builtin_amdgcn_exp2f(S[qt][kt][j] - mx); S[qt][kt][j] = p; l += p; }
        }
        l = sum_rows4(l);
        l += __builtin_amdgcn_exp2f(sink - mx);
        linv[qt] = 1.0f / l;
#pragma unroll
        for (int kk = 0; kk < 6; ++kk) {
            u32x4 w; w.x = cvt_pk_bf16(S[qt][2 * kk][0], S[qt][2 * kk][1]); w.y = cvt_pk_bf16(S[qt][2 * kk][2], S[qt][2 * kk][3]);
            w.z = cvt_pk_bf16(S[qt][2 * kk + 1][0], S[qt][2 * kk + 1][1]); w.w = cvt_pk_bf16(S[qt][2 * kk + 1][2], S[qt][2 * kk + 1][3]);
            pf[qt][kk] = __builtin_bit_cast(bf16x8, w);
        }
    }
    f32x4 O[2][4];
    const int kkmax = (nkt - 1) >> 1;
    LAS const unsigned char* vb = buf + ATT_VT_OFF + fr * ATT_VT_STRIDE + g * 8;
#pragma unroll
    for (int dt = 0; dt < 4; ++dt) {
        O[0][dt] = (f32x4){0.f, 0.f, 0.f, 0.f}; O[1][dt] = (f32x4){0.f, 0.f, 0.f, 0.f};
#pragma unroll
        for (int kk = 0; kk < 6; ++kk) {
            const int kkc = kk < kkmax ? kk : kkmax;
            const u32x2 a0 = *(LAS const u32x2*)(vb + dt * 16 * ATT_VT_STRIDE + kkc * 64), a1 = *(LAS const u32x2*)(vb + dt * 16 * ATT_VT_STRIDE + kkc * 64 + 32);
            u32x4 aw; aw.x = a0.x; aw.y = a0.y; aw.z = a1.x; aw.w = a1.y;
            const bf16x8 af = __builtin_bit_cast(bf16x8, aw);
            O[0][dt] = __builtin_amdgcn_mfma_f32_16x16x32_bf16(af, pf[0][kk], O[0][dt], 0, 0, 0);
            O[1][dt] = __builtin_amdgcn_mfma_f32_16x16x32_bf16(af, pf[1][kk], O[1][dt], 0, 0, 0);
        }
    }
#pragma unroll
    for (int qt = 0; qt < 2; ++qt) {
        bf16_t* ob = (qt ? o1 : o0) + (size_t)fr * D + 4 * g;
#pragma unroll
        for (int dt = 0; dt < 4; ++dt) {
            const f32x4 v = O[qt][dt] * linv[qt];
            u32x2 w; w.x = cvt_pk_bf16(v[0], v[1]); w.y = cvt_pk_bf16(v[2], v[3]);
            *(u32x2*)(ob + dt * 16) = w;
        }
    }
}

__device__ __forceinline__ void attn_phase(ArgsRef a, LAS unsigned char* lds, int tid, int first, int G) {
    asm volatile("" : "+v"(tid));
    unsigned char* ws = a.ws;
    const int lane = tid & 63, wave = __builtin_amdgcn_readfirstlane(tid >> 6), fr = lane & 15, g = lane >> 4;
    const bf16_t* Q = (const bf16_t*)(ws + WS_Q); bf16_t* MIX = (bf16_t*)(ws + WS_MIX);
    const float* sinks = a.in[12];
    if (first >= ATT_UNITS) return;
    AttUnit cur = att_decode(ws, first);
    u32x4 kp[3], vp[3];
    att_stage_load(cur, tid, kp, vp);
    int par = 0;
    for (int unit = first; unit < ATT_UNITS; unit += G, par ^= 1) {
        LAS unsigned char* buf = lds + par * ATT_BUF;
        att_stage_write(cur, tid, buf, kp, vp);
        const bf16_t* q0; const bf16_t* q1; bf16_t* o0; bf16_t* o1; float sk0, sk1; bool work;
        if (!cur.sample) { const int kh = unit & 1, c = (unit >> 1) & 127, b = unit >> 8, h = kh * 4 + (wave >> 1), tok0 = c * 64 + (wave & 1) * 32;
            q0 = Q + ((size_t)(b * TP + tok0)) * 512 + h * 64; q1 = q0 + 16 * 512;
            o0 = MIX + ((size_t)(b * TP + tok0)) * D + 512 + h * 64; o1 = o0 + 16 * D; sk0 = sk1 = sinks[h] * LOG2E; work = true; }
        else { const int p = unit - ATT_UNITS_P, b = p >> 1, kh = p & 1, h0 = kh * 4 + (wave & 1) * 2;
            q0 = Q + ((size_t)(MP + b * TS)) * 512 + h0 * 64; q1 = q0 + 64;
            o0 = MIX + ((size_t)(MP + b * TS)) * D + 512 + h0 * 64; o1 = o0 + 64; sk0 = sinks[h0] * LOG2E; sk1 = sinks[h0 + 1] * LOG2E; work = wave < 2; }
        bf16x8 qf[2][2];
        qf[0][0] = *(const bf16x8*)(q0 + fr * 512 + g * 8); qf[0][1] = *(const bf16x8*)(q0 + fr * 512 + 32 + g * 8);
        qf[1][0] = *(const bf16x8*)(q1 + fr * 512 + g * 8); qf[1][1] = *(const bf16x8*)(q1 + fr * 512 + 32 + g * 8);
        const int nkt = cur.nkt;
        __syncthreads();
        const int nu = unit + G < ATT_UNITS ? unit + G : unit;
        cur = att_decode(ws, nu);
        att_stage_load(cur, tid, kp, vp);
        if (work) attn_compute(qf, buf, nkt, sk0, sk1, o0, o1, lane);
    }
    __syncthreads();
}

struct ConvUnit { const bf16_t* ub; int jmin; size_t orow; };
__device__ __forceinline__ ConvUnit conv_decode(unsigned char* ws, int cu, int ch) {
    ConvUnit u;
    if (cu < MP / 16) { const int b = cu >> 9, t0 = (cu & 511) * 16; u.ub = (const bf16_t*)(ws + WS_UP) + ((size_t)(b * TP) + t0 - HIST) * CC + ch; u.jmin = HIST - t0; u.orow = (size_t)b * TP + t0; }
    else { const int b = cu - MP / 16; u.ub = (const bf16_t*)(ws + WS_US) + ((size_t)(b * USROWS)) * CC + ch; u.jmin = 0; u.orow = (size_t)MP + b * TS; }
    return u;
}
__device__ __forceinline__ void conv_phase(ArgsRef a, LAS unsigned char* lds, int tid, int first, int G) {
    asm volatile("" : "+v"(tid));
    unsigned char* ws = a.ws;
    const int ch = tid, wave = tid >> 6, lane = tid & 63;
    if (first >= CONV_UNITS) return;
    const float* wdw = a.in[13] + ch;
    float w[CW];
#pragma unroll
    for (int j = 0; j < CW; ++j) w[j] = wdw[j * CC];
    const float bias = a.in[14][ch];
    const f32x4 gc0 = *(const f32x4*)(a.in[15] + 4 * lane), gc1 = *(const f32x4*)(a.in[15] + 256 + 4 * lane);
    const f32x4 bc0 = *(const f32x4*)(a.in[16] + 4 * lane), bc1 = *(const f32x4*)(a.in[16] + 256 + 4 * lane);
    ConvUnit cur = conv_decode(ws, first, ch);
    bf16_t xr[HIST + 16];
#pragma unroll
    for (int j = 0; j < HIST + 16; ++j) { const int jc = j > cur.jmin ? j : cur.jmin; xr[j] = cur.ub[(size_t)jc * CC]; }
    int par = 0;
    for (int cu = first; cu < CONV_UNITS; cu += G, par ^= 1) {
        const int jmin = cur.jmin; const size_t orow = cur.orow;
        float acc[16];
#pragma unroll
        for (int i = 0; i < 16; ++i) acc[i] = bias;
#pragma unroll
        for (int j = 0; j < HIST + 16; ++j) {
            const float xv = (j >= jmin) ? bf2f(xr[j]) : 0.f;
#pragma unroll
            for (int i = 0; i < 16; ++i) { if (j - i >= 0 && j - i < CW) acc[i] += xv * w[j - i]; }
        }
        __builtin_amdgcn_sched_barrier(0);
        { const int nu = cu + G < CONV_UNITS ? cu + G : cu;
          cur = conv_decode(ws, nu, ch);
#pragma unroll
          for (int j = 0; j < HIST + 16; ++j) { const int jc = j > cur.jmin ? j : cur.jmin; xr[j] = cur.ub[(size_t)jc * CC]; } }
        __builtin_amdgcn_sched_barrier(0);
        LAS float* yb = (LAS float*)lds + par * (16 * CC);
#pragma unroll
        for (int i = 0; i < 16; ++i) yb[i * CC + ch] = acc[i];
        __syncthreads();
        bf16_t* MIX = (bf16_t*)(ws + WS_MIX) + orow * D;
        {
            const int tok = 2 * wave;
            f32x4 v0 = *(const LAS f32x4*)(yb + tok * CC + 4 * lane), v1 = *(const LAS f32x4*)(yb + tok * CC + 256 + 4 * lane);
            f32x4 z0 = *(const LAS f32x4*)(yb + (tok + 1) * CC + 4 * lane), z1 = *(const LAS f32x4*)(yb + (tok + 1) * CC + 256 + 4 * lane);
            float sa = (v0[0] + v0[1]) + (v0[2] + v0[3]) + (v1[0] + v1[1]) + (v1[2] + v1[3]);
            float sb = (z0[0] + z0[1]) + (z0[2] + z0[3]) + (z1[0] + z1[1]) + (z1[2] + z1[3]);
            wave_sum2(sa, sb);
            const float ma = sa * (1.0f / CC), mb = sb * (1.0f / CC);
            v0 = v0 - ma; v1 = v1 - ma; z0 = z0 - mb; z1 = z1 - mb;
            float qa = (v0[0] * v0[0] + v0[1] * v0[1]) + (v0[2] * v0[2] + v0[3] * v0[3]) + (v1[0] * v1[0] + v1[1] * v1[1]) + (v1[2] * v1[2] + v1[3] * v1[3]);
            float qb = (z0[0] * z0[0] + z0[1] * z0[1]) + (z0[2] * z0[2] + z0[3] * z0[3]) + (z1[0] * z1[0] + z1[1] * z1[1]) + (z1[2] * z1[2] + z1[3] * z1[3]);
            wave_sum2(qa, qb);
            const float ra = rsqrtf(qa * (1.0f / CC) + EPS), rb = rsqrtf(qb * (1.0f / CC) + EPS);
            v0 = v0 * ra * gc0 + bc0; v1 = v1 * ra * gc1 + bc1; z0 = z0 * rb * gc0 + bc0; z1 = z1 * rb * gc1 + bc1;
            u32x2 o0, o1, p0, p1;
            o0.x = cvt_pk_bf16(silu_f(v0[0]), silu_f(v0[1])); o0.y = cvt_pk_bf16(silu_f(v0[2]), silu_f(v0[3]));
            o1.x = cvt_pk_bf16(silu_f(v1[0]), silu_f(v1[1])); o1.y = cvt_pk_bf16(silu_f(v1[2]), silu_f(v1[3]));
            p0.x = cvt_pk_bf16(silu_f(z0[0]), silu_f(z0[1])); p0.y = cvt_pk_bf16(silu_f(z0[2]), silu_f(z0[3]));
            p1.x = cvt_pk_bf16(silu_f(z1[0]), silu_f(z1[1])); p1.y = cvt_pk_bf16(silu_f(z1[2]), silu_f(z1[3]));
            *(u32x2*)(MIX + (size_t)tok * D + 4 * lane) = o0; *(u32x2*)(MIX + (size_t)tok * D + 256 + 4 * lane) = o1;
            *(u32x2*)(MIX + (size_t)(tok + 1) * D + 4 * lane) = p0; *(u32x2*)(MIX + (size_t)(tok + 1) * D + 256 + 4 * lane) = p1;
        }
    }
    __syncthreads();
}

#define XB_TMO      128
#define XB_XCNT(j)  (256  + 64 * (j))
#define XB_XSUB(j)  (1280 + 64 * (j))
#define XB_XGEN(j)  (2304 + 64 * (j))
#define XB_TOP      3328
#define XB_TOPGEN   3392
#define XCD_BAR_WORDS 3456
#define XB_SPIN_CAP (1u << 18)
__device__ __forceinline__ unsigned xb_ld(unsigned* p)              { return __hip_atomic_load(p, __ATOMIC_RELAXED, __HIP_MEMORY_SCOPE_AGENT); }
__device__ __forceinline__ unsigned xb_add(unsigned* p, unsigned v) { return __hip_atomic_fetch_add(p, v, __ATOMIC_RELAXED, __HIP_MEMORY_SCOPE_AGENT); }
__device__ __forceinline__ unsigned xb_xcc_id() { return (unsigned)__builtin_amdgcn_s_getreg((3 << 11) | 20) & 0xFu; }
#define XB_SPIN(cond, bar) do { unsigned _sp = 0; while (cond) { __builtin_amdgcn_s_sleep(1); \
    if ((++_sp & 255u) == 0u) { if (xb_ld(&(bar)[XB_TMO])) break; if (_sp > XB_SPIN_CAP) { atomicAdd(&(bar)[XB_TMO], 1u); break; } } } } while (0)
struct XcdBarrier { unsigned* bar; unsigned x; volatile LAS unsigned* st; };
__device__ __forceinline__ XcdBarrier xcd_barrier_post(unsigned* bar, volatile LAS unsigned* st, int wave_) {
    XcdBarrier b; b.bar = bar; b.x = (unsigned)__builtin_amdgcn_readfirstlane((int)xb_xcc_id()); b.st = st;
    if (wave_ == 0 && lane_now() == 0) (void)xb_add(&bar[XB_XCNT(b.x)], 1u);
    return b;
}
__device__ __forceinline__ void xcd_barrier_complete(unsigned* bar, unsigned x, unsigned& nloc, unsigned& nx) {
    const unsigned G = gridDim.x * gridDim.y * gridDim.z;
    unsigned sum, cnt, mine, sp = 0u;
    for (;;) {
        sum = 0u; cnt = 0u; mine = 0u;
#pragma unroll
        for (unsigned j = 0; j < 16; ++j) { const unsigned c = xb_ld(&bar[XB_XCNT(j)]); sum += c; cnt += (c > 0u) ? 1u : 0u; mine = (j == x) ? c : mine; }
        if (sum == G) break;
        __builtin_amdgcn_s_sleep(1);
        if ((++sp & 255u) == 0u) { if (xb_ld(&bar[XB_TMO])) break; if (sp > XB_SPIN_CAP) { atomicAdd(&bar[XB_TMO], 1u); break; } }
    }
    nloc = mine > 0u ? mine : 1u; nx = cnt > 0u ? cnt : 1u;
}
__device__ __forceinline__ void xcd_barrier(const XcdBarrier& b, int wave_) {
    asm volatile("s_waitcnt vmcnt(0)" ::: "memory");
    __syncthreads();
    if (wave_ == 0 && lane_now() == 0) {
        unsigned* bar = b.bar; unsigned bx = b.x; asm volatile("" : "+s"(bx));
        __builtin_amdgcn_s_waitcnt(0);
        unsigned nloc = b.st[0], nx = b.st[1];
        if (nloc == 0u) { xcd_barrier_complete(bar, bx, nloc, nx); b.st[0] = nloc; b.st[1] = nx; }
        const unsigned old = xb_add(&bar[XB_XSUB(bx)], 1u);
        const unsigned gen = old / nloc;
        if (old + 1u == (gen + 1u) * nloc) {
            __builtin_amdgcn_fence(__ATOMIC_RELEASE, "agent");
            asm volatile("s_waitcnt vmcnt(0)" ::: "memory");
            const unsigned og = xb_add(&bar[XB_TOP], 1u);
            const unsigned tg = og / nx;
            if (og + 1u == (tg + 1u) * nx) xb_add(&bar[XB_TOPGEN], 1u);
            else XB_SPIN(xb_ld(&bar[XB_TOPGEN]) == tg, bar);
            __builtin_amdgcn_fence(__ATOMIC_ACQUIRE, "agent");
            xb_add(&bar[XB_XGEN(bx)], 1u);
            asm volatile("s_waitcnt vmcnt(0)" ::: "memory");
        } else {
            XB_SPIN(xb_ld(&bar[XB_XGEN(bx)]) == gen, bar);
            __builtin_amdgcn_fence(__ATOMIC_ACQUIRE, "agent");
            asm volatile("s_waitcnt vmcnt(0)" ::: "memory");
        }
    }
    __syncthreads();
}
constexpr int MISC_OFF = 151552;
constexpr size_t CTL_ZERO_BYTES = 65536;
constexpr int CW_BAR = 4096;

__global__ void __launch_bounds__(512, 2) hymba_fwd(Args a_) {
    extern __shared__ __attribute__((aligned(16))) unsigned char lds_raw[];
    LAS unsigned char* lds = (LAS unsigned char*)lds_raw;
    unsigned char* ws = a_.ws;
    const int wave = __builtin_amdgcn_readfirstlane((int)threadIdx.x >> 6);
#define lane lane_now()
#define tid (wave * 64 + lane_now())
    const int G = gridDim.x, bid = blockIdx.x;
    for (int u = wave * 64 + lane_now(); u < (LDS_BYTES - MISC_OFF) / 4; u += 512) ((LAS unsigned*)(lds + MISC_OFF))[u] = 0u;
    __syncthreads();
    const XcdBarrier bar = xcd_barrier_post((unsigned*)ws + CW_BAR, (volatile LAS unsigned*)(lds + MISC_OFF) + 8, wave);
#define GRID_BAR() xcd_barrier(bar, wave)

    bf16_t* AB = (bf16_t*)(ws + WS_AB); bf16_t* ACT = (bf16_t*)(ws + WS_ACT);
    float* ssq0 = (float*)(ws + WS_SSQ0); float* ssq1 = (float*)(ws + WS_SSQ1); float* ssq2 = (float*)(ws + WS_SSQ2);

#ifndef PROBE_DUP
#define PROBE_DUP -1
#endif
#ifndef PHASE_MASK
#define PHASE_MASK 0xff
#endif
#define REPS(k) if (PHASE_MASK & (1 << (k))) for (int rep_ = 0; rep_ < ((PROBE_DUP == (k)) ? 2 : 1); ++rep_)
#define ARGS_HERE() ArgsRef a = *args_now()
    REPS(0) { ARGS_HERE(); p0_prologue(a, lds, wave); GRID_BAR(); }
    REPS(1) {
    { int bs_ = bid, gs_ = G; asm volatile("" : "+s"(bs_), "+s"(gs_));
      pg8::Gemm g{(const bf16_t*)(ws + WS_A8), (const bf16_t*)(ws + WS_W1Q), MP, NUP, D / 2}; pg8::StaticOrder S; S.init(MP, NUP, gs_, bs_, 16);
      EpiSwigluI8 E{ACT, (const float*)(ws + WS_RS), (const float*)(ws + WS_CS1), lds};
      for (int pass = 0; pass < 2; ++pass) { if (((pass ^ (bs_ >> 6)) & 1) == 0) { pg8::gemm_phase<EpiSwigluI8, pg8::StaticOrder, true, true, true>(lds, g, S, E, wave); } else { small_gemm<1, 4, true>((const bf16_t*)(ws + WS_A8), (const bf16_t*)(ws + WS_W1Q), NUP, D / 2, E, lds, bs_, gs_, wave, lane); } } }
    GRID_BAR(); }
    REPS(2) {
    { int bs_ = bid, gs_ = G; asm volatile("" : "+s"(bs_), "+s"(gs_));
      pg8::Gemm g{ACT, (const bf16_t*)(ws + WS_W2T), MP, D, FF}; pg8::StaticOrder S; S.init(MP, D, gs_, bs_);
      ARGS_HERE(); EpiResid<0> E{a.in[0], a.in[1], nullptr, AB, ssq1, 0.5f};
      for (int pass = 0; pass < 2; ++pass) { if (((pass ^ (bs_ >> 6)) & 1) == 0) { pg8::gemm_phase<EpiResid<0>, pg8::StaticOrder, true, true>(lds, g, S, E, wave); } else { small_gemm<8, 2, false>(ACT, (const bf16_t*)(ws + WS_W2T), D, FF, E, lds, bs_, gs_, wave, lane); } } }
    GRID_BAR(); }
    REPS(3) {
    { int bs_ = bid, gs_ = G; asm volatile("" : "+s"(bs_), "+s"(gs_));
      pg8::Gemm g{AB, (const bf16_t*)(ws + WS_WINT), MP, NIN, D}; pg8::StaticOrder S; S.init(MP, NIN, gs_, bs_);
      ARGS_HERE(); EpiInProj E{ws, a.in[10], a.in[11], a.out, lds};
      pg8::gemm_phase<EpiInProj, pg8::StaticOrder, true, true>(lds, g, S, E, wave);
      const bool side = (rep_ == 0) && (bid >= G / 2);
      if (side) { int ln = lane; asm volatile("" : "+v"(ln));
        for (int nb = bid - G / 2; nb < NUP / 32; nb += G - G / 2) w8_strip(a.in[19], a.in[18], (signed char*)(ws + WS_W3Q), (float*)(ws + WS_CS3), nb, lds, wave, ln); }
      small_gemm<1, 4, false>(AB, (const bf16_t*)(ws + WS_WINT), NIN, D, E, lds, gs_ - 1 - bs_, gs_, wave, lane, 2);
      if (side) { int ln = lane; asm volatile("" : "+v"(ln));
        const int idx = bid - G / 2, nsm = G - 112 - G / 2;
        const int nconv = nsm * 8 + (G - G / 2 - nsm) * 6;
        const int rank = idx < nsm ? idx * 8 + wave : (wave >= 2 ? nsm * 8 + (idx - nsm) * 6 + (wave - 2) : (1 << 28));
        weights_convert(a, lds, NITEMS_EARLY + I_UP, NITEMS, rank, nconv, wave, ln); } }
    GRID_BAR(); }
    REPS(4) {
#ifndef PROBE_P4SUB
#define PROBE_P4SUB 0
#endif
    ARGS_HERE();
    if (!(rep_ == 1 && PROBE_P4SUB == 1)) conv_phase(a, lds, tid, G - 1 - bid, G);
    if (!(rep_ == 1 && PROBE_P4SUB == 2)) attn_phase(a, lds, tid, bid, G);
    GRID_BAR(); }
    REPS(5) {
    { int bs_ = bid, gs_ = G; asm volatile("" : "+s"(bs_), "+s"(gs_));
      pg8::Gemm g{(const bf16_t*)(ws + WS_MIX), (const bf16_t*)(ws + WS_WOT), MP, D, D}; pg8::StaticOrder S; S.init(MP, D, gs_, bs_);
      EpiResid<1> E{nullptr, nullptr, nullptr, AB, ssq2, 1.0f};
      for (int pass = 0; pass < 2; ++pass) { if (((pass ^ (bs_ >> 6)) & 1) == 0) { pg8::gemm_phase<EpiResid<1>, pg8::StaticOrder, true, true>(lds, g, S, E, wave); } else { small_gemm<8, 2, false>((const bf16_t*)(ws + WS_MIX), (const bf16_t*)(ws + WS_WOT), D, D, E, lds, bs_, gs_, wave, lane); } } }
    GRID_BAR(); }
    { const int gw = bid * 8 + wave, NGW = G * 8; int ln = lane; asm volatile("" : "+v"(ln));
      for (int m0 = gw * 4; m0 < M; m0 += NGW * 4) q8_rows<4>(ws, ssq2, m0, ln);
      GRID_BAR(); }
    REPS(6) {
    { int bs_ = bid, gs_ = G; asm volatile("" : "+s"(bs_), "+s"(gs_));
      pg8::Gemm g{(const bf16_t*)(ws + WS_A8), (const bf16_t*)(ws + WS_W3Q), MP, NUP, D / 2}; pg8::StaticOrder S; S.init(MP, NUP, gs_, bs_, 16);
      EpiSwigluI8 E{ACT, (const float*)(ws + WS_RS), (const float*)(ws + WS_CS3), lds};
      for (int pass = 0; pass < 2; ++pass) { if (((pass ^ (bs_ >> 6)) & 1) == 0) { pg8::gemm_phase<EpiSwigluI8, pg8::StaticOrder, true, true, true>(lds, g, S, E, wave); } else { small_gemm<1, 4, true>((const bf16_t*)(ws + WS_A8), (const bf16_t*)(ws + WS_W3Q), NUP, D / 2, E, lds, bs_, gs_, wave, lane); } } }
    GRID_BAR(); }
    REPS(7) { int bs_ = bid, gs_ = G; asm volatile("" : "+s"(bs_), "+s"(gs_));
      pg8::Gemm g{ACT, (const bf16_t*)(ws + WS_W4T), MP, D, FF}; pg8::StaticOrder S; S.init(MP, D, gs_, bs_);
      ARGS_HERE(); EpiResid<2> E{nullptr, nullptr, a.out, AB, nullptr, 0.5f};
      for (int pass = 0; pass < 2; ++pass) { if (((pass ^ (bs_ >> 6)) & 1) == 0) { pg8::gemm_phase<EpiResid<2>, pg8::StaticOrder, true, true>(lds, g, S, E, wave); } else { small_gemm<8, 2, false>(ACT, (const bf16_t*)(ws + WS_W4T), D, FF, E, lds, bs_, gs_, wave, lane); } } }
}
#undef lane
#undef tid

extern "C" void kernel_launch(void* const* d_in, const int* in_sizes, int n_in, void* d_out, int out_size, void* d_ws, size_t ws_size, hipStream_t stream) {
    static int grid = 0;
    if (grid == 0) {
        if (n_in != 21 || (size_t)out_size != O_END || ws_size < WS_END) { fprintf(stderr, "kernel_launch: unexpected shapes: n_in %d out %d ws %zu (need %zu)\n", n_in, out_size, ws_size, (size_t)WS_END); grid = -1; return; }
        int dev = 0, cus = 0, per_cu = 0;
        (void)hipGetDevice(&dev);
        (void)hipDeviceGetAttribute(&cus, hipDeviceAttributeMultiprocessorCount, dev);
        if (cus != 256) fprintf(stderr, "kernel_launch: note: built for a 256-CU device (one workgroup per CU), this device reports %d\n", cus);
        if (hipFuncSetAttribute((const void*)hymba_fwd, hipFuncAttributeMaxDynamicSharedMemorySize, LDS_BYTES) != hipSuccess) { fprintf(stderr, "kernel_launch: hipFuncSetAttribute failed\n"); grid = -1; return; }
        if (hipOccupancyMaxActiveBlocksPerMultiprocessor(&per_cu, (const void*)hymba_fwd, 512, LDS_BYTES) != hipSuccess || per_cu < 1) { fprintf(stderr, "kernel_launch: occupancy query failed (%d)\n", per_cu); grid = -1; (void)hipGetLastError(); return; }
        grid = cus;
    }
    if (grid < 0) return;
    Args a{};
    for (int i = 0; i < 21; ++i) a.in[i] = (const float*)d_in[i];
    a.out = (float*)d_out; a.ws = (unsigned char*)d_ws;
    for (int i = 0; i < 8; ++i) a.inv[i] = powf(500000.0f, -(float)i / 8.0f);
    if (hipMemsetAsync(d_ws, 0, CTL_ZERO_BYTES, stream) != hipSuccess) { fprintf(stderr, "kernel_launch: memset failed\n"); return; }
    hipLaunchKernelGGL(hymba_fwd, dim3(grid), dim3(512), LDS_BYTES, stream, a);
    const hipError_t e = hipPeekAtLastError();
    if (e != hipSuccess) fprintf(stderr, "kernel_launch: launch failed: %s (grid %d)\n", hipGetErrorString(e), grid);
}
```

Baseline: 1.139 ms.

## Pipeline residual epilogues, inline rope, faster int8 packing, rebalance side work across phases

Bundles many unrelated changes. The residual epilogue now double-buffers its prefetches, and the rope table is replaced by sin/cos computed inline. The in-projection gains are staged in LDS and the GLU uses exp2/rcp. Int8 quantization uses a magic-number pack in place of rintf loops, and the depthwise conv is vectorized over output pairs. The small_gemm loop peel is restructured, weight conversion moves into the SwiGLU phases, and q8_rows assignment is reordered. The risks are extra register pressure from double-buffered prefetches and a duplicate macro definition of EPI_BIG_CALL_PIPE.

```diff
diff --git a/kernel.hip b/kernel.hip
--- a/kernel.hip
+++ b/kernel.hip
@@ -259,6 +259,65 @@
             _Pragma("unroll") for (int i = 0; i < PF; ++i) { const int rg = gq * PF + i; \
                 rows(acc[rg >> 2][0][rg & 3][0], acc[rg >> 2][0][rg & 3][1], acc[rg >> 2][1][rg & 3][0], acc[rg >> 2][1][rg & 3][1], row0 + (rg >> 2) * 128 + (rg & 3) * 16, u.pn, wc, fq, p[i]); } } \
     }
+#define EPI_BIG_CALL_PIPE() \
+    __device__ __forceinline__ void operator()(AccRef acc, const pg8::Unit& u, int wr, int wc, int fr, int fq) const { \
+        { const int l_ = lane_now(); fr = l_ & 15; fq = (l_ >> 4) & 3; } \
+        const int row0 = u.pm * 256 + wr * 64 + fr; \
+        constexpr int NG = 8 / PF; \
+        Pre p[2][PF]; \
+        asm volatile("" ::: "memory"); \
+        _Pragma("unroll") for (int i = 0; i < PF; ++i) p[0][i] = pre_big(row0 + (i >> 2) * 128 + (i & 3) * 16, u.pn, wc, fq); \
+        _Pragma("unroll") for (int gq = 0; gq < NG; ++gq) { \
+            asm volatile("" ::: "memory"); \
+            if (gq + 1 < NG) { _Pragma("unroll") for (int i = 0; i < PF; ++i) { const int rg = (gq + 1) * PF + i; p[(gq + 1) & 1][i] = pre_big(row0 + (rg >> 2) * 128 + (rg & 3) * 16, u.pn, wc, fq); } } \
+            asm volatile("" ::: "memory"); \
+            _Pragma("unroll") for (int i = 0; i < PF; ++i) { const int rg = gq * PF + i; \
+                rows(acc[rg >> 2][0][rg & 3][0], acc[rg >> 2][0][rg & 3][1], acc[rg >> 2][1][rg & 3][0], acc[rg >> 2][1][rg & 3][1], row0 + (rg >> 2) * 128 + (rg & 3) * 16, u.pn, wc, fq, p[gq & 1][i]); } } \
+    }
+#define EPI_BIG_CALL_NAMED(NAME) \
+    __device__ __forceinline__ void NAME(AccRef acc, const pg8::Unit& u, int wr, int wc, int fr, int fq) const { \
+        { const int l_ = lane_now(); fr = l_ & 15; fq = (l_ >> 4) & 3; }     \
+        const int row0 = u.pm * 256 + wr * 64 + fr; \
+        _Pragma("unroll") for (int gq = 0; gq < 8 / PF; ++gq) { \
+            Pre p[PF]; \
+            asm volatile("" ::: "memory"); \
+            _Pragma("unroll") for (int i = 0; i < PF; ++i) { const int rg = gq * PF + i; p[i] = pre_big(row0 + (rg >> 2) * 128 + (rg & 3) * 16, u.pn, wc, fq); }     \
+            asm volatile("" ::: "memory"); \
+            _Pragma("unroll") for (int i = 0; i < PF; ++i) { const int rg = gq * PF + i; \
+                rows(acc[rg >> 2][0][rg & 3][0], acc[rg >> 2][0][rg & 3][1], acc[rg >> 2][1][rg & 3][0], acc[rg >> 2][1][rg & 3][1], row0 + (rg >> 2) * 128 + (rg & 3) * 16, u.pn, wc, fq, p[i]); } } \
+    }
+#define EPI_BIG_CALL_PIPE() \
+    __device__ __forceinline__ void NAME(AccRef acc, const pg8::Unit& u, int wr, int wc, int fr, int fq) const { \
+        { const int l_ = lane_now(); fr = l_ & 15; fq = (l_ >> 4) & 3; } \
+        const int row0 = u.pm * 256 + wr * 64 + fr; \
+        constexpr int NG = 8 / PF; \
+        Pre p[2][PF]; \
+        asm volatile("" ::: "memory"); \
+        _Pragma("unroll") for (int i = 0; i < PF; ++i) p[0][i] = pre_big(row0 + (i >> 2) * 128 + (i & 3) * 16, u.pn, wc, fq); \
+        _Pragma("unroll") for (int gq = 0; gq < NG; ++gq) { \
+            asm volatile("" ::: "memory"); \
+            if (gq + 1 < NG) { _Pragma("unroll") for (int i = 0; i < PF; ++i) { const int rg = (gq + 1) * PF + i; p[(gq + 1) & 1][i] = pre_big(row0 + (rg >> 2) * 128 + (rg & 3) * 16, u.pn, wc, fq); } } \
+            asm volatile("" ::: "memory"); \
+            _Pragma("unroll") for (int i = 0; i < PF; ++i) { const int rg = gq * PF + i; \
+                rows(acc[rg >> 2][0][rg & 3][0], acc[rg >> 2][0][rg & 3][1], acc[rg >> 2][1][rg & 3][0], acc[rg >> 2][1][rg & 3][1], row0 + (rg >> 2) * 128 + (rg & 3) * 16, u.pn, wc, fq, p[gq & 1][i]); } } \
+    }
+#define EPI_BIG_CALL_PIPE_NAMED(NAME) \
+    __device__ __forceinline__ void NAME(AccRef acc, const pg8::Unit& u, int wr, int wc, int fr, int fq) const { \
+        { const int l_ = lane_now(); fr = l_ & 15; fq = (l_ >> 4) & 3; } \
+        const int row0 = u.pm * 256 + wr * 64 + fr; \
+        constexpr int NG = 8 / PF; \
+        Pre p[2][PF]; \
+        asm volatile("" ::: "memory"); \
+        _Pragma("unroll") for (int i = 0; i < PF; ++i) p[0][i] = pre_big(row0 + (i >> 2) * 128 + (i & 3) * 16, u.pn, wc, fq); \
+        _Pragma("unroll") for (int gq = 0; gq < NG; ++gq) { \
+            asm volatile("" ::: "memory"); \
+            if (gq + 1 < NG) { _Pragma("unroll") for (int i = 0; i < PF; ++i) { const int rg = (gq + 1) * PF + i; p[(gq + 1) & 1][i] = pre_big(row0 + (rg >> 2) * 128 + (rg & 3) * 16, u.pn, wc, fq); } } \
+            asm volatile("" ::: "memory"); \
+            _Pragma("unroll") for (int i = 0; i < PF; ++i) { const int rg = gq * PF + i; \
+                rows(acc[rg >> 2][0][rg & 3][0], acc[rg >> 2][0][rg & 3][1], acc[rg >> 2][1][rg & 3][0], acc[rg >> 2][1][rg & 3][1], row0 + (rg >> 2) * 128 + (rg & 3) * 16, u.pn, wc, fq, p[gq & 1][i]); } } \
+    }
+#define EPI_BIG_CALL_SEL() \
+    __device__ __forceinline__ void operator()(AccRef acc, const pg8::Unit& u, int wr, int wc, int fr, int fq) const { call_pipe(acc, u, wr, wc, fr, fq); }
 __device__ __forceinline__ f32x4 ssq_quarter(const float* ssq, int r, int fq) { return *(const f32x4*)(ssq + (size_t)r * 16 + 4 * fq); }
 __device__ __forceinline__ float rstd_from(const f32x4& q) {
     float s = (q.x + q.y) + (q.z + q.w);
@@ -348,7 +407,7 @@
 };
 
 template <int MODE> struct EpiResid {
-    static constexpr bool PERM = true; static constexpr int PF = (MODE == 0) ? 2 : 4;
+    static constexpr bool PERM = true; static constexpr int PF = (MODE == 0) ? 1 : 2;
     static constexpr int NST = (MODE == 2) ? 16 : (MODE == 1) ? 12 : 6;
     const float* resP; const float* resS;
     float* out; bf16_t* xb; float* ssq; float scale;
@@ -387,9 +446,12 @@
             if (fq == 0) ssq[(size_t)r * 16 + pn * 4 + wc] = ss;
         }
     }
-    EPI_BIG_CALL()
+    EPI_BIG_CALL_NAMED(call_plain)
+    EPI_BIG_CALL_PIPE_NAMED(call_pipe)
+    EPI_BIG_CALL_SEL()
 };
 
+constexpr int GAIN_LDS_OFF = 151552 + 1024;
 struct EpiInProj {
     static constexpr bool PERM = true; static constexpr int PF = 1; static constexpr int NST = 0;
     unsigned char* ws; const float* gq; const float* gk; float* out; LAS unsigned char* lds;
@@ -405,8 +467,16 @@
         if (pn < 4) {
             const int ch0 = pn * 128 + wc * 32 + 8 * fq;
             float o[8];
-#pragma unroll
-            for (int j = 0; j < 4; ++j) { o[j] = (c00[j] * rs) * sigmoid_f(c10[j] * rs); o[4 + j] = (c01[j] * rs) * sigmoid_f(c11[j] * rs); }
+            { const float nrs = -LOG2E * rs, irs = __builtin_amdgcn_rcpf(rs);
+#pragma unroll
+              for (int p = 0; p < 4; ++p) {
+                  const f32x4& cv = (p < 2) ? c00 : c01; const f32x4& cg = (p < 2) ? c10 : c11; const int j = (p & 1) * 2;
+                  const f32x2 T = (f32x2){cg[j], cg[j + 1]} * nrs;
+                  f32x2 E; E.x = __builtin_amdgcn_exp2f(T.x); E.y = __builtin_amdgcn_exp2f(T.y);
+                  const f32x2 Dn = E * irs + irs;
+                  f32x2 R; R.x = __builtin_amdgcn_rcpf(Dn.x); R.y = __builtin_amdgcn_rcpf(Dn.y);
+                  const f32x2 O = (f32x2){cv[j], cv[j + 1]} * R;
+                  o[2 * p] = O.x; o[2 * p + 1] = O.y; } }
             u32x4 w; w.x = cvt_pk_bf16(o[0], o[1]); w.y = cvt_pk_bf16(o[2], o[3]); w.z = cvt_pk_bf16(o[4], o[5]); w.w = cvt_pk_bf16(o[6], o[7]);
             bf16_t* ud = sample ? (bf16_t*)(ws + WS_US) + ((size_t)(b * USROWS + HIST + t)) * CC + ch0 : (bf16_t*)(ws + WS_UP) + (size_t)r * CC + ch0;
             *(u32x4*)ud = w;
@@ -417,8 +487,8 @@
         } else if (pn < 6 || wc < 2) {
             const bool isq = pn < 6;
             const int h = isq ? (pn - 4) * 4 + wc : wc;
-            const float* gg = isq ? gq : gk;
-            const f32x4 g00 = *(const f32x4*)(gg + 8 * fq), g01 = *(const f32x4*)(gg + 8 * fq + 4), g10 = *(const f32x4*)(gg + 32 + 8 * fq), g11 = *(const f32x4*)(gg + 32 + 8 * fq + 4);
+            LAS const float* gg = (LAS const float*)(lds + GAIN_LDS_OFF) + (isq ? 0 : 64);
+            const f32x4 g00 = *(LAS const f32x4*)(gg + 8 * fq), g01 = *(LAS const f32x4*)(gg + 8 * fq + 4), g10 = *(LAS const f32x4*)(gg + 32 + 8 * fq), g11 = *(LAS const f32x4*)(gg + 32 + 8 * fq + 4);
             const float osc = isq ? QSCALE : 1.0f;
             f32x4 v00 = c00 * rs, v01 = c01 * rs, v10 = c10 * rs, v11 = c11 * rs;
             float ss = (v00[0] * v00[0] + v00[1] * v00[1]) + (v00[2] * v00[2] + v00[3] * v00[3]) + (v01[0] * v01[0] + v01[1] * v01[1]) + (v01[2] * v01[2] + v01[3] * v01[3])
@@ -430,13 +500,14 @@
 #pragma unroll
             for (int j = 0; j < 4; ++j) { p0[j] = __shfl_xor(v00[j], 16); p1[j] = __shfl_xor(v01[j], 16);     }
             if (fq < 2) {
-                const f32x2* rp = (const f32x2*)(ws + WS_ROPE) + (size_t)pos * 8;
-                const float sg = (fq == 0) ? -1.0f : 1.0f;
+                constexpr float INVR[8] = {1.591549431e-01f, 3.086376340e-02f, 5.985185713e-03f, 1.160663641e-03f, 2.250790790e-04f, 4.364795279e-05f, 8.464330808e-06f, 1.641426263e-06f};
+                const float sg = (fq == 0) ? -1.0f : 1.0f, fpos = (float)pos;
 #pragma unroll
                 for (int j = 0; j < 4; ++j) {
-                    const f32x2 cs0 = rp[j], cs1 = rp[4 + j];
-                    v00[j] = v00[j] * cs0.x + sg * p0[j] * cs0.y;
-                    v01[j] = v01[j] * cs1.x + sg * p1[j] * cs1.y;
+                    const float f0 = __builtin_amdgcn_fractf(fpos * INVR[j]), f1 = __builtin_amdgcn_fractf(fpos * INVR[4 + j]);
+                    const float c0 = __builtin_amdgcn_cosf(f0), s0 = __builtin_amdgcn_sinf(f0), c1 = __builtin_amdgcn_cosf(f1), s1 = __builtin_amdgcn_sinf(f1);
+                    v00[j] = v00[j] * c0 + sg * p0[j] * s0;
+                    v01[j] = v01[j] * c1 + sg * p1[j] * s1;
                 }
             }
             u32x4 w0, w1;
@@ -504,17 +575,20 @@
 #define SG_MMA(af, bf) do { _Pragma("unroll") for (int s_ = 0; s_ < 2; ++s_) _Pragma("unroll") for (int bj = 0; bj < 2; ++bj) _Pragma("unroll") for (int n = 0; n < 2; ++n) { \
             _Pragma("unroll") for (int mi = 0; mi < MT; ++mi) acc[mi][bj][n] = pg8::mma16(bf[s_][bj][n], af[s_][mi], acc[mi][bj][n]); } } while (0)
             SG_LOAD(afA, bfA, b0);
-            for (int kb = b0; kb < b1; kb += 2) {
-                const int kb1 = (kb + 1 < b1) ? kb + 1 : b1 - 1, kb2 = (kb + 2 < b1) ? kb + 2 : b1 - 1;
+            int kb = b0;
+            for (; kb + 2 < b1; kb += 2) {
                 __builtin_amdgcn_sched_barrier(0);
-                SG_LOAD(afB, bfB, kb1);
+                SG_LOAD(afB, bfB, kb + 1);
                 __builtin_amdgcn_sched_barrier(0);
                 SG_MMA(afA, bfA);
                 __builtin_amdgcn_sched_barrier(0);
-                SG_LOAD(afA, bfA, kb2);
+                SG_LOAD(afA, bfA, kb + 2);
                 __builtin_amdgcn_sched_barrier(0);
-                if (kb + 1 < b1) SG_MMA(afB, bfB);
+                SG_MMA(afB, bfB);
             }
+            __builtin_amdgcn_sched_barrier(0);
+            if (kb + 1 < b1) { SG_LOAD(afB, bfB, kb + 1); __builtin_amdgcn_sched_barrier(0); SG_MMA(afA, bfA); SG_MMA(afB, bfB); }
+            else { SG_MMA(afA, bfA); }
 #undef SG_LOAD
 #undef SG_MMA
         }
@@ -610,6 +684,13 @@
 }
 
 
+__device__ __forceinline__ unsigned q8_pack4(float a, float b, float c, float d, float inv) {
+    const f32x2 M = (f32x2){12582912.0f, 12582912.0f};
+    const f32x2 t01 = (f32x2){a, b} * inv + M, t23 = (f32x2){c, d} * inv + M;
+    const unsigned p01 = __builtin_amdgcn_perm(__float_as_uint(t01.y), __float_as_uint(t01.x), 0x0c0c0400u);
+    const unsigned p23 = __builtin_amdgcn_perm(__float_as_uint(t23.y), __float_as_uint(t23.x), 0x04000c0cu);
+    return p01 | p23;
+}
 __device__ __forceinline__ void w8_strip(const float* W, const float* g, signed char* Wq, float* cs, int nb, LAS unsigned char* lds, int wave, int lane) {
     LAS float* scr = (LAS float*)(lds + wave * 16896);
     LAS float* red = (LAS float*)(lds + 139264);
@@ -648,9 +729,7 @@
     for (int j = 0; j < 4; ++j) { const int n = (lane >> 3) + 8 * j; const float inv = mx[j] > 0.f ? 127.0f / mx[j] : 0.f;
         if (wave == 0 && c == 0) cs[nb * 32 + n] = mx[j] > 0.f ? mx[j] * (1.0f / 127.0f) : 1.0f;
 #pragma unroll
-        for (int h = 0; h < 2; ++h) { unsigned lo = 0u, hi = 0u;
-#pragma unroll
-            for (int i = 0; i < 4; ++i) { lo |= ((unsigned)(int)rintf(val[h][j][i] * inv) & 0xffu) << (8 * i); hi |= ((unsigned)(int)rintf(val[h][j][4 + i] * inv) & 0xffu) << (8 * i); }
+        for (int h = 0; h < 2; ++h) { const unsigned lo = q8_pack4(val[h][j][0], val[h][j][1], val[h][j][2], val[h][j][3], inv), hi = q8_pack4(val[h][j][4], val[h][j][5], val[h][j][6], val[h][j][7], inv);
             *(u32x2*)(Wq + (size_t)(nb * 32 + n) * D + k0 + 64 * h + 8 * c) = (u32x2){lo, hi}; } }
     __syncthreads();
 }
@@ -666,21 +745,16 @@
         float v[16];
 #pragma unroll
         for (int i = 0; i < 4; ++i) { const unsigned a = xa[q][i], b = xb[q][i];
-            v[2 * i] = __uint_as_float(a << 16) * rstd; v[2 * i + 1] = __uint_as_float(a & 0xffff0000u) * rstd; v[8 + 2 * i] = __uint_as_float(b << 16) * rstd; v[8 + 2 * i + 1] = __uint_as_float(b & 0xffff0000u) * rstd; }
+            v[2 * i] = __uint_as_float(a << 16); v[2 * i + 1] = __uint_as_float(a & 0xffff0000u); v[8 + 2 * i] = __uint_as_float(b << 16); v[8 + 2 * i + 1] = __uint_as_float(b & 0xffff0000u); }
         float m = 0.f;
 #pragma unroll
         for (int i = 0; i < 16; ++i) m = fmaxf(m, fabsf(v[i]));
         m = dpp_max16(m); m = max_rows4(m);
         const float inv = m > 0.f ? 127.0f / m : 0.f;
-        unsigned p[4];
-#pragma unroll
-        for (int i = 0; i < 4; ++i) { unsigned w = 0u;
-#pragma unroll
-            for (int e = 0; e < 4; ++e) w |= ((unsigned)(int)rintf(v[4 * i + e] * inv) & 0xffu) << (8 * e);
-            p[i] = w; }
         signed char* orow = A8 + (size_t)(m0 + q) * D;
-        *(u32x2*)(orow + 8 * lane) = (u32x2){p[0], p[1]}; *(u32x2*)(orow + 512 + 8 * lane) = (u32x2){p[2], p[3]};
-        if (lane == 0) RS[m0 + q] = m > 0.f ? m * (1.0f / 127.0f) : 1.0f;
+        *(u32x2*)(orow + 8 * lane) = (u32x2){q8_pack4(v[0], v[1], v[2], v[3], inv), q8_pack4(v[4], v[5], v[6], v[7], inv)};
+        *(u32x2*)(orow + 512 + 8 * lane) = (u32x2){q8_pack4(v[8], v[9], v[10], v[11], inv), q8_pack4(v[12], v[13], v[14], v[15], inv)};
+        if (lane == 0) RS[m0 + q] = m > 0.f ? m * rstd * (1.0f / 127.0f) : 1.0f;
     }
 }
 template <int NR> __device__ __forceinline__ void x_rows(ArgsRef a, int m0, int lane) {
@@ -735,29 +809,23 @@
         unsigned* o4 = (unsigned*)(A8 + (size_t)m * D) + lane;
 #pragma unroll
         for (int j = 0; j < 4; ++j) { const f32x4 x4 = v[q][j];
-            o4[64 * j] = ((unsigned)(int)rintf(x4.x * inv) & 0xffu) | (((unsigned)(int)rintf(x4.y * inv) & 0xffu) << 8) | (((unsigned)(int)rintf(x4.z * inv) & 0xffu) << 16) | (((unsigned)(int)rintf(x4.w * inv) & 0xffu) << 24); }
+            o4[64 * j] = q8_pack4(x4.x, x4.y, x4.z, x4.w, inv); }
         if (lane == 0) RS[m] = mx > 0.f ? mx * rstd * (1.0f / 127.0f) : 1.0f; }
 }
 
-__device__ __forceinline__ void p0_prologue(ArgsRef a, LAS unsigned char* lds, int wave_) {
+__device__ __forceinline__ void p0_xpart(ArgsRef a, int wave_) {
+    const int lane = lane_now();
+    const int gw = blockIdx.x * 8 + wave_, NGW = gridDim.x * 8;
+    for (int m0 = gw * 8; m0 < MP; m0 += NGW * 8) xq8_rows<8>(a, m0, lane);
+    for (int m = MP + gw; m < M; m += NGW) xq8_rows<1>(a, m, lane);
+}
+__device__ __forceinline__ void p0_wpart(ArgsRef a, LAS unsigned char* lds, int wave_) {
     const int tid = wave_ * 64 + lane_now();
     const int lane = tid & 63, wave = tid >> 6;
     const int gw = blockIdx.x * 8 + wave, NGW = gridDim.x * 8;
     unsigned char* ws = a.ws;
     for (int nb = blockIdx.x; nb < NUP / 32; nb += gridDim.x) w8_strip(a.in[6], a.in[5], (signed char*)(ws + WS_W1Q), (float*)(ws + WS_CS1), nb, lds, wave, lane);
-    { const int nsw = (NUP / 32) * 8, gwr = gw >= nsw ? gw - nsw : gw + NGW - nsw;
-      weights_convert(a, lds, I_UP, NITEMS_EARLY, NGW > nsw ? gwr : gw, NGW, wave, lane); }
-    for (int m0 = gw * 8; m0 < MP; m0 += NGW * 8) xq8_rows<8>(a, m0, lane);
-    for (int m = MP + gw; m < M; m += NGW) xq8_rows<1>(a, m, lane);
     const int gt = blockIdx.x * 512 + tid, NGT = gridDim.x * 512;
-    f32x2* rope = (f32x2*)(ws + WS_ROPE);
-    for (int i = gt; i < TP * 8; i += NGT) {
-        const int pos = i >> 3, k = i & 7;
-        const float ang = (float)pos * a.inv[k];
-        const double rev = (double)ang * 0.15915494309189535;
-        const float fr = (float)(rev - rint(rev));
-        rope[i] = (f32x2){__builtin_amdgcn_cosf(fr), __builtin_amdgcn_sinf(fr)};
-    }
     bf16_t* KS = (bf16_t*)(ws + WS_KS); bf16_t* VTS = (bf16_t*)(ws + WS_VTS); bf16_t* US = (bf16_t*)(ws + WS_US);
     for (int i = gt; i < NBS * WIN * 128; i += NGT) {
         const int c = i & 127, row = (i >> 7) & (WIN - 1), b = i >> 14;
@@ -773,6 +841,9 @@
         US[((size_t)(b * USROWS + row)) * CC + c] = f2bf(uv);
         if (row >= TS) a.out[O_CSS + ((size_t)(b * HIST + row - TS)) * CC + c] = uv;
     }
+}
+__device__ __forceinline__ void p0_prologue(ArgsRef a, LAS unsigned char* lds, int wave_) {
+    if (blockIdx.x & 1) { p0_xpart(a, wave_); p0_wpart(a, lds, wave_); } else { p0_wpart(a, lds, wave_); p0_xpart(a, wave_); }
 }
 
 constexpr int ATT_VT_OFF = 192 * 128, ATT_VT_STRIDE = 400, ATT_BUF = ATT_VT_OFF + 64 * ATT_VT_STRIDE;
@@ -812,15 +883,17 @@
         else { const int jmax = (u.nkt >> 2) - 1, j = i < jmax ? i : jmax; const int d = (p & 511) >> 3, q = p & 7; *(LAS u32x4*)(buf + ATT_VT_OFF + d * ATT_VT_STRIDE + j * 128 + q * 16) = vp[i]; }
     }
 }
+__device__ __forceinline__ float max3f(float a, float b, float c) { float r; asm("v_max3_f32 %0, %1, %2, %3" : "=v"(r) : "v"(a), "v"(b), "v"(c)); return r; }
+template <bool FULL>
 __device__ __forceinline__ void attn_compute(const bf16x8 (&qf)[2][2], LAS const unsigned char* buf, int nkt, float sink0, float sink1, bf16_t* o0, bf16_t* o1, int lane) {
     const int fr = lane & 15, g = lane >> 4;
     f32x4 S[2][12];
     const float NEG = -INFINITY;
 #pragma unroll
     for (int kt = 0; kt < 12; ++kt) {
-        const int ktc = kt < nkt ? kt : nkt - 1, row = ktc * 16 + fr, sw = (row >> 1) & 7;
+        const int ktc = FULL ? kt : (kt < nkt ? kt : nkt - 1), row = ktc * 16 + fr, sw = (row >> 1) & 7;
         const bf16x8 k0 = *(LAS const bf16x8*)(buf + row * 128 + ((g ^ sw) << 4)), k1 = *(LAS const bf16x8*)(buf + row * 128 + (((g + 4) ^ sw) << 4));
-        const bool ok = kt < nkt;
+        const bool ok = FULL || kt < nkt;
 #pragma unroll
         for (int qt = 0; qt < 2; ++qt) {
             f32x4 c = (f32x4){0.f, 0.f, 0.f, 0.f};
@@ -835,14 +908,16 @@
         const float sink = qt ? sink1 : sink0;
         float mx = sink;
 #pragma unroll
-        for (int kt = 0; kt < 12; ++kt) mx = fmaxf(mx, fmaxf(fmaxf(S[qt][kt][0], S[qt][kt][1]), fmaxf(S[qt][kt][2], S[qt][kt][3])));
+        for (int kt = 0; kt < 12; ++kt) mx = max3f(max3f(mx, S[qt][kt][0], S[qt][kt][1]), S[qt][kt][2], S[qt][kt][3]);
         mx = max_rows4(mx);
-        float l = 0.f;
+        f32x4 l4 = (f32x4){0.f, 0.f, 0.f, 0.f}; const float nm_ = -mx; const f32x4 nmx = (f32x4){nm_, nm_, nm_, nm_};
 #pragma unroll
         for (int kt = 0; kt < 12; ++kt) {
-#pragma unroll
-            for (int j = 0; j < 4; ++j) { const float p = __builtin_amdgcn_exp2f(S[qt][kt][j] - mx); S[qt][kt][j] = p; l += p; }
-        }
+            const f32x4 d = S[qt][kt] + nmx;
+            f32x4 p; p.x = __builtin_amdgcn_exp2f(d.x); p.y = __builtin_amdgcn_exp2f(d.y); p.z = __builtin_amdgcn_exp2f(d.z); p.w = __builtin_amdgcn_exp2f(d.w);
+            S[qt][kt] = p; l4 += p;
+        }
+        float l = (l4.x + l4.y) + (l4.z + l4.w);
         l = sum_rows4(l);
         l += __builtin_amdgcn_exp2f(sink - mx);
         linv[qt] = 1.0f / l;
@@ -910,7 +985,7 @@
         const int nu = unit + G < ATT_UNITS ? unit + G : unit;
         cur = att_decode(ws, nu);
         att_stage_load(cur, tid, kp, vp);
-        if (work) attn_compute(qf, buf, nkt, sk0, sk1, o0, o1, lane);
+        if (work) { if (nkt == 12) attn_compute<true>(qf, buf, nkt, sk0, sk1, o0, o1, lane); else attn_compute<false>(qf, buf, nkt, sk0, sk1, o0, o1, lane); }
     }
     __syncthreads();
 }
@@ -928,9 +1003,14 @@
     const int ch = tid, wave = tid >> 6, lane = tid & 63;
     if (first >= CONV_UNITS) return;
     const float* wdw = a.in[13] + ch;
-    float w[CW];
-#pragma unroll
-    for (int j = 0; j < CW; ++j) w[j] = wdw[j * CC];
+    f32x2 R[CW + 1];
+    { float w[CW];
+#pragma unroll
+      for (int j = 0; j < CW; ++j) w[j] = wdw[j * CC];
+      R[0] = (f32x2){w[0], 0.f};
+#pragma unroll
+      for (int k = 1; k < CW; ++k) R[k] = (f32x2){w[k], w[k - 1]};
+      R[CW] = (f32x2){0.f, w[CW - 1]}; }
     const float bias = a.in[14][ch];
     const f32x4 gc0 = *(const f32x4*)(a.in[15] + 4 * lane), gc1 = *(const f32x4*)(a.in[15] + 256 + 4 * lane);
     const f32x4 bc0 = *(const f32x4*)(a.in[16] + 4 * lane), bc1 = *(const f32x4*)(a.in[16] + 256 + 4 * lane);
@@ -941,14 +1021,15 @@
     int par = 0;
     for (int cu = first; cu < CONV_UNITS; cu += G, par ^= 1) {
         const int jmin = cur.jmin; const size_t orow = cur.orow;
-        float acc[16];
-#pragma unroll
-        for (int i = 0; i < 16; ++i) acc[i] = bias;
+        f32x2 acc2[8];
+#pragma unroll
+        for (int p = 0; p < 8; ++p) acc2[p] = (f32x2){bias, bias};
 #pragma unroll
         for (int j = 0; j < HIST + 16; ++j) {
             const float xv = (j >= jmin) ? bf2f(xr[j]) : 0.f;
-#pragma unroll
-            for (int i = 0; i < 16; ++i) { if (j - i >= 0 && j - i < CW) acc[i] += xv * w[j - i]; }
+            const f32x2 X = (f32x2){xv, xv};
+#pragma unroll
+            for (int p = 0; p < 8; ++p) { if (j - 2 * p >= 0 && j - 2 * p <= CW) acc2[p] = X * R[(j - 2 * p >= 0 && j - 2 * p <= CW) ? j - 2 * p : 0] + acc2[p]; }
         }
         __builtin_amdgcn_sched_barrier(0);
         { const int nu = cu + G < CONV_UNITS ? cu + G : cu;
@@ -958,7 +1039,7 @@
         __builtin_amdgcn_sched_barrier(0);
         LAS float* yb = (LAS float*)lds + par * (16 * CC);
 #pragma unroll
-        for (int i = 0; i < 16; ++i) yb[i * CC + ch] = acc[i];
+        for (int i = 0; i < 16; ++i) yb[i * CC + ch] = (i & 1) ? acc2[i >> 1].y : acc2[i >> 1].x;
         __syncthreads();
         bf16_t* MIX = (bf16_t*)(ws + WS_MIX) + orow * D;
         {
@@ -1080,28 +1161,29 @@
     { int bs_ = bid, gs_ = G; asm volatile("" : "+s"(bs_), "+s"(gs_));
       pg8::Gemm g{(const bf16_t*)(ws + WS_A8), (const bf16_t*)(ws + WS_W1Q), MP, NUP, D / 2}; pg8::StaticOrder S; S.init(MP, NUP, gs_, bs_, 16);
       EpiSwigluI8 E{ACT, (const float*)(ws + WS_RS), (const float*)(ws + WS_CS1), lds};
-      for (int pass = 0; pass < 2; ++pass) { if (((pass ^ (bs_ >> 6)) & 1) == 0) { pg8::gemm_phase<EpiSwigluI8, pg8::StaticOrder, true, true, true>(lds, g, S, E, wave); } else { small_gemm<1, 4, true>((const bf16_t*)(ws + WS_A8), (const bf16_t*)(ws + WS_W1Q), NUP, D / 2, E, lds, bs_, gs_, wave, lane); } } }
+      small_gemm<1, 4, true>((const bf16_t*)(ws + WS_A8), (const bf16_t*)(ws + WS_W1Q), NUP, D / 2, E, lds, bs_, gs_, wave, lane);
+      if (rep_ == 0) { ARGS_HERE(); int ln = lane; asm volatile("" : "+v"(ln));
+        weights_convert(a, lds, I_UP, NITEMS_EARLY, wave >= 3 ? bs_ * 5 + (wave - 3) : (1 << 28), gs_ * 5, wave, ln); }
+      __syncthreads();
+      pg8::gemm_phase<EpiSwigluI8, pg8::StaticOrder, true, true, true>(lds, g, S, E, wave); }
     GRID_BAR(); }
     REPS(2) {
     { int bs_ = bid, gs_ = G; asm volatile("" : "+s"(bs_), "+s"(gs_));
       pg8::Gemm g{ACT, (const bf16_t*)(ws + WS_W2T), MP, D, FF}; pg8::StaticOrder S; S.init(MP, D, gs_, bs_);
       ARGS_HERE(); EpiResid<0> E{a.in[0], a.in[1], nullptr, AB, ssq1, 0.5f};
-      for (int pass = 0; pass < 2; ++pass) { if (((pass ^ (bs_ >> 6)) & 1) == 0) { pg8::gemm_phase<EpiResid<0>, pg8::StaticOrder, true, true>(lds, g, S, E, wave); } else { small_gemm<8, 2, false>(ACT, (const bf16_t*)(ws + WS_W2T), D, FF, E, lds, bs_, gs_, wave, lane); } } }
+      for (int pass = 0; pass < 2; ++pass) { if ((((pass ^ (bs_ >> 6)) & 1) == 0)) { pg8::gemm_phase<EpiResid<0>, pg8::StaticOrder, true, true>(lds, g, S, E, wave); } else { small_gemm<8, 2, false>(ACT, (const bf16_t*)(ws + WS_W2T), D, FF, E, lds, bs_, gs_, wave, lane); } } }
     GRID_BAR(); }
     REPS(3) {
     { int bs_ = bid, gs_ = G; asm volatile("" : "+s"(bs_), "+s"(gs_));
       pg8::Gemm g{AB, (const bf16_t*)(ws + WS_WINT), MP, NIN, D}; pg8::StaticOrder S; S.init(MP, NIN, gs_, bs_);
       ARGS_HERE(); EpiInProj E{ws, a.in[10], a.in[11], a.out, lds};
+      { const int t_ = wave * 64 + lane_now(); if (t_ < 128) ((LAS float*)(lds + GAIN_LDS_OFF))[t_] = (t_ < 64) ? a.in[10][t_] : a.in[11][t_ - 64]; __syncthreads(); }
       pg8::gemm_phase<EpiInProj, pg8::StaticOrder, true, true>(lds, g, S, E, wave);
       const bool side = (rep_ == 0) && (bid >= G / 2);
       if (side) { int ln = lane; asm volatile("" : "+v"(ln));
         for (int nb = bid - G / 2; nb < NUP / 32; nb += G - G / 2) w8_strip(a.in[19], a.in[18], (signed char*)(ws + WS_W3Q), (float*)(ws + WS_CS3), nb, lds, wave, ln); }
       small_gemm<1, 4, false>(AB, (const bf16_t*)(ws + WS_WINT), NIN, D, E, lds, gs_ - 1 - bs_, gs_, wave, lane, 2);
-      if (side) { int ln = lane; asm volatile("" : "+v"(ln));
-        const int idx = bid - G / 2, nsm = G - 112 - G / 2;
-        const int nconv = nsm * 8 + (G - G / 2 - nsm) * 6;
-        const int rank = idx < nsm ? idx * 8 + wave : (wave >= 2 ? nsm * 8 + (idx - nsm) * 6 + (wave - 2) : (1 << 28));
-        weights_convert(a, lds, NITEMS_EARLY + I_UP, NITEMS, rank, nconv, wave, ln); } }
+ }
     GRID_BAR(); }
     REPS(4) {
 #ifndef PROBE_P4SUB
@@ -1115,21 +1197,29 @@
     { int bs_ = bid, gs_ = G; asm volatile("" : "+s"(bs_), "+s"(gs_));
       pg8::Gemm g{(const bf16_t*)(ws + WS_MIX), (const bf16_t*)(ws + WS_WOT), MP, D, D}; pg8::StaticOrder S; S.init(MP, D, gs_, bs_);
       EpiResid<1> E{nullptr, nullptr, nullptr, AB, ssq2, 1.0f};
-      for (int pass = 0; pass < 2; ++pass) { if (((pass ^ (bs_ >> 6)) & 1) == 0) { pg8::gemm_phase<EpiResid<1>, pg8::StaticOrder, true, true>(lds, g, S, E, wave); } else { small_gemm<8, 2, false>((const bf16_t*)(ws + WS_MIX), (const bf16_t*)(ws + WS_WOT), D, D, E, lds, bs_, gs_, wave, lane); } } }
+      for (int pass = 0; pass < 2; ++pass) { if ((((pass ^ (bs_ >> 6)) & 1) == 0)) { pg8::gemm_phase<EpiResid<1>, pg8::StaticOrder, true, true>(lds, g, S, E, wave); } else { small_gemm<8, 2, false>((const bf16_t*)(ws + WS_MIX), (const bf16_t*)(ws + WS_WOT), D, D, E, lds, bs_, gs_, wave, lane); } } }
     GRID_BAR(); }
     { const int gw = bid * 8 + wave, NGW = G * 8; int ln = lane; asm volatile("" : "+v"(ln));
-      for (int m0 = gw * 4; m0 < M; m0 += NGW * 4) q8_rows<4>(ws, ssq2, m0, ln);
+      if (G == 256) {
+        const int base = (bid & 7) * 4096 + (bid >> 3) * 128 + wave * 16;
+        q8_rows<8>(ws, ssq2, base, ln); q8_rows<8>(ws, ssq2, base + 8, ln);
+        for (int m = MP + gw; m < M; m += NGW) q8_rows<1>(ws, ssq2, m, ln);
+      } else { for (int m0 = gw * 8; m0 < M; m0 += NGW * 8) q8_rows<8>(ws, ssq2, m0, ln); }
       GRID_BAR(); }
     REPS(6) {
     { int bs_ = bid, gs_ = G; asm volatile("" : "+s"(bs_), "+s"(gs_));
       pg8::Gemm g{(const bf16_t*)(ws + WS_A8), (const bf16_t*)(ws + WS_W3Q), MP, NUP, D / 2}; pg8::StaticOrder S; S.init(MP, NUP, gs_, bs_, 16);
       EpiSwigluI8 E{ACT, (const float*)(ws + WS_RS), (const float*)(ws + WS_CS3), lds};
-      for (int pass = 0; pass < 2; ++pass) { if (((pass ^ (bs_ >> 6)) & 1) == 0) { pg8::gemm_phase<EpiSwigluI8, pg8::StaticOrder, true, true, true>(lds, g, S, E, wave); } else { small_gemm<1, 4, true>((const bf16_t*)(ws + WS_A8), (const bf16_t*)(ws + WS_W3Q), NUP, D / 2, E, lds, bs_, gs_, wave, lane); } } }
+      small_gemm<1, 4, true>((const bf16_t*)(ws + WS_A8), (const bf16_t*)(ws + WS_W3Q), NUP, D / 2, E, lds, bs_, gs_, wave, lane);
+      if (rep_ == 0) { ARGS_HERE(); int ln = lane; asm volatile("" : "+v"(ln));
+        weights_convert(a, lds, NITEMS_EARLY + I_UP, NITEMS, wave >= 3 ? bs_ * 5 + (wave - 3) : (1 << 28), gs_ * 5, wave, ln); }
+      __syncthreads();
+      pg8::gemm_phase<EpiSwigluI8, pg8::StaticOrder, true, true, true>(lds, g, S, E, wave); }
     GRID_BAR(); }
     REPS(7) { int bs_ = bid, gs_ = G; asm volatile("" : "+s"(bs_), "+s"(gs_));
       pg8::Gemm g{ACT, (const bf16_t*)(ws + WS_W4T), MP, D, FF}; pg8::StaticOrder S; S.init(MP, D, gs_, bs_);
       ARGS_HERE(); EpiResid<2> E{nullptr, nullptr, a.out, AB, nullptr, 0.5f};
-      for (int pass = 0; pass < 2; ++pass) { if (((pass ^ (bs_ >> 6)) & 1) == 0) { pg8::gemm_phase<EpiResid<2>, pg8::StaticOrder, true, true>(lds, g, S, E, wave); } else { small_gemm<8, 2, false>(ACT, (const bf16_t*)(ws + WS_W4T), D, FF, E, lds, bs_, gs_, wave, lane); } } }
+      for (int pass = 0; pass < 2; ++pass) { if ((((pass ^ (bs_ >> 6)) & 1) == 0)) { pg8::gemm_phase<EpiResid<2>, pg8::StaticOrder, true, true>(lds, g, S, E, wave); } else { small_gemm<8, 2, false>(ACT, (const bf16_t*)(ws + WS_W4T), D, FF, E, lds, bs_, gs_, wave, lane); } } }
 }
 #undef lane
 #undef tid
```

Result: faster. 1.094 ms (median of 2 runs) (-3.9%).
